# Kernel optimization log

Measured on AMD Instinct MI355X. Metric: run time of the kernel, lower is better.

The kernel has to match this reference:

```python
"""One inference step of a 4-layer hybrid decoder trunk (Hymba-style parallel head groups).

Each layer (post-norm, DeepNorm residual scaling alpha=(2*DEPTH)^(1/4)):
  p   = x @ W_in          single combined projection; columns split into
                          [attention q|k|v (8 heads x 64)] + [RWKV-7 r|k|v (8 heads x 64) + decay/iclr/gate(/value-residual) LoRA-down]
  att = dilated sliding-window softmax attention (rotary q/k), every head evaluates the three
        (window, dilation) patterns (128,1),(512,4),(2048,16) over keys gathered by stride, and the three
        outputs are merged per position/head weighted by their softmax denominators; then RMS-normalised * gain
  rwk = RWKV-7 time mixing on the RWKV columns: width-2 causal token-shift lerp, data-dependent decay,
        vector in-context learning rate, generalised delta-rule state update, per-head GroupNorm, bonus, gate
  x1  = LayerNorm(alpha*x + concat(att, rwk) @ W_out)
  y   = LayerNorm(alpha*x1 + relu(x1 @ W_up)^2 @ W_down)

Inputs: x_prompt (BATCH, SEQ, D_MODEL) at positions 0..SEQ-1; x_sample (DEC_BATCH, DEC_SEQ, D_MODEL) at
positions PAST_LEN..PAST_LEN+DEC_SEQ-1 with per-layer state:
  state_shift (DEPTH, DEC_BATCH, D_MODEL)                       last layer-input row (token shift)
  state_wkv   (DEPTH, DEC_BATCH, N_RWKV_HEADS, HEAD_DIM, HEAD_DIM) RWKV-7 matrix state [value, key]
  cache_k / cache_v (DEPTH, DEC_BATCH, min(WINDOW_MAX, PAST_LEN), N_ATT_HEADS, HEAD_DIM)
        rotated keys / values of the last min(2048, PAST_LEN) positions (contiguous window buffer)
Returns the tuple
  (y_prompt (BATCH, SEQ, D_MODEL), y_sample (DEC_BATCH, DEC_SEQ, D_MODEL),
   new_shift_prompt (DEPTH, BATCH, D_MODEL), new_shift_sample (DEPTH, DEC_BATCH, D_MODEL),
   new_wkv_prompt (DEPTH, BATCH, H_r, 64, 64), new_wkv_sample (DEPTH, DEC_BATCH, H_r, 64, 64),
   new_k_prompt, new_v_prompt (DEPTH, BATCH, min(WINDOW_MAX, SEQ), H_a, 64),
   new_k_sample, new_v_sample (DEPTH, DEC_BATCH, DEC_SEQ, H_a, 64))
"""
import jax, jax.numpy as jnp
from jax import lax

D_MODEL = 1024
BATCH = 2
SEQ = 8192
DEPTH = 4
DEC_BATCH = 32
DEC_SEQ = 1
PAST_LEN = 8192

HEAD_DIM = 64
N_ATT_HEADS = D_MODEL // (2 * HEAD_DIM)
N_RWKV_HEADS = D_MODEL // HEAD_DIM - N_ATT_HEADS
ATT_W = N_ATT_HEADS * HEAD_DIM
RWKV_W = N_RWKV_HEADS * HEAD_DIM
LORA_DECAY = 64
LORA_ICLR = 64
LORA_GATE = 128
LORA_VRES = 32
ATT_COLS = 3 * ATT_W
RWKV_COLS = 3 * RWKV_W + LORA_DECAY + LORA_ICLR + LORA_GATE
DILATED_PATTERNS = ((128, 1), (512, 4), (2048, 16))
WINDOW_MAX = max(w for w, _ in DILATED_PATTERNS)
BAND_BLOCK = 128
ROPE_THETA = 10000.0
D_FF = 4 * D_MODEL
DEEPNORM_ALPHA = (2.0 * DEPTH) ** 0.25
DEEPNORM_BETA = (8.0 * DEPTH) ** -0.25
LN_EPS = 1e-5
GN_EPS = 64e-5
RMS_EPS = 1e-6
F32 = jnp.float32


def layer_norm(x, g, b):
    xf = x.astype(F32)
    mu = xf.mean(-1, keepdims=True)
    var = jnp.square(xf - mu).mean(-1, keepdims=True)
    return ((xf - mu) * lax.rsqrt(var + LN_EPS) * g.astype(F32) + b.astype(F32)).astype(x.dtype)


def rope(x, pos):
    half = HEAD_DIM // 2
    inv = ROPE_THETA ** (-jnp.arange(half, dtype=F32) * (2.0 / HEAD_DIM))
    ang = pos.astype(F32)[:, None] * inv[None, :]
    cos = jnp.cos(ang)[None, :, None, :]
    sin = jnp.sin(ang)[None, :, None, :]
    xf = x.astype(F32)
    x1, x2 = xf[..., :half], xf[..., half:]
    return jnp.concatenate([x1 * cos - x2 * sin, x1 * sin + x2 * cos], -1).astype(x.dtype)


def combine_dilations(outs, lses):
    wts = jax.nn.softmax(jnp.stack(lses, 0), axis=0)
    return jnp.einsum('pbth,pbthd->bthd', wts, jnp.stack(outs, 0))


def dilated_band_attention(q, k, v, dilation, n_back):
    """Causal attention of position t to t, t-d, ..., t-n_back*d. Positions are split into d residue
    classes (t = m*d + r); inside a class the pattern is a width-(n_back+1) causal band, evaluated over
    banded blocks (current + previous block of BAND_BLOCK class positions).
    Returns normalised output (B, T, H, Dh) float32 and log-denominator (B, T, H) float32."""
    B, T, H, Dh = q.shape
    span = dilation * BAND_BLOCK
    Tp = -(-T // span) * span
    M = Tp // dilation
    nb = M // BAND_BLOCK

    def to_blocks(a):
        a = jnp.pad(a, ((0, 0), (0, Tp - T), (0, 0), (0, 0)))
        a = a.reshape(B, M, dilation, H, Dh).transpose(0, 2, 1, 3, 4)
        return a.reshape(B, dilation, nb, BAND_BLOCK, H, Dh)

    def with_prev(a):
        prev = jnp.pad(a[:, :, :-1], ((0, 0), (0, 0), (1, 0), (0, 0), (0, 0), (0, 0)))
        return jnp.concatenate([prev, a], axis=3)

    qb = to_blocks(q)
    kb = with_prev(to_blocks(k))
    vb = with_prev(to_blocks(v))
    s = jnp.einsum('brnqhd,brnkhd->brnhqk', qb, kb, preferred_element_type=F32) * (HEAD_DIM ** -0.5)
    qi = jnp.arange(BAND_BLOCK)
    ki = jnp.arange(2 * BAND_BLOCK) - BAND_BLOCK
    dist = qi[:, None] - ki[None, :]
    key_m = jnp.arange(nb)[:, None] * BAND_BLOCK + ki[None, :]
    valid = ((dist >= 0) & (dist <= n_back))[None] & (key_m >= 0)[:, None, :]
    s = jnp.where(valid[None, None, :, None], s, -jnp.inf)
    mx = s.max(-1, keepdims=True)
    e = jnp.exp(s - mx)
    den = e.sum(-1, keepdims=True)
    o = jnp.einsum('brnhqk,brnkhd->brnhqd', e, vb.astype(F32)) / den
    lse = (mx + jnp.log(den))[..., 0]
    o = o.transpose(0, 1, 2, 4, 3, 5).reshape(B, dilation, M, H, Dh)
    o = o.transpose(0, 2, 1, 3, 4).reshape(B, Tp, H, Dh)[:, :T]
    lse = lse.transpose(0, 1, 2, 4, 3).reshape(B, dilation, M, H)
    lse = lse.transpose(0, 2, 1, 3).reshape(B, Tp, H)[:, :T]
    return o, lse


def dilated_attention_prompt(q, k, v):
    outs, lses = [], []
    for window, dilation in DILATED_PATTERNS:
        o, l = dilated_band_attention(q, k, v, dilation, window // dilation)
        outs.append(o)
        lses.append(l)
    return combine_dilations(outs, lses)


def dilated_attention_decode(q, k_new, v_new, k_buf, v_buf):
    L = k_buf.shape[1]
    S = q.shape[1]
    k_ext = jnp.concatenate([k_buf.astype(k_new.dtype), k_new], axis=1)
    v_ext = jnp.concatenate([v_buf.astype(v_new.dtype), v_new], axis=1)
    outs, lses = [], []
    for window, dilation in DILATED_PATTERNS:
        offs = jnp.arange(window // dilation + 1) * dilation
        idx = L + jnp.arange(S)[:, None] - offs[None, :]
        valid = idx >= 0
        idx = jnp.maximum(idx, 0)
        kg = jnp.take(k_ext, idx, axis=1)
        vg = jnp.take(v_ext, idx, axis=1)
        s = jnp.einsum('bshd,bsjhd->bshj', q, kg, preferred_element_type=F32) * (HEAD_DIM ** -0.5)
        s = jnp.where(valid[None, :, None, :], s, -jnp.inf)
        mx = s.max(-1, keepdims=True)
        e = jnp.exp(s - mx)
        den = e.sum(-1, keepdims=True)
        outs.append(jnp.einsum('bshj,bsjhd->bshd', e, vg.astype(F32)) / den)
        lses.append((mx + jnp.log(den))[..., 0])
    return combine_dilations(outs, lses)


def token_shift(p, p_prev0, mu):
    prev = jnp.concatenate([p_prev0[:, None], p[:, :-1]], axis=1)
    return p + (prev - p) * mu


def rwkv7_time_mix(z, v_first, wkv0, lp):
    B, T, _ = z.shape
    H, N = N_RWKV_HEADS, HEAD_DIM
    z = z.astype(F32)
    r = z[..., :RWKV_W]
    k = z[..., RWKV_W:2 * RWKV_W]
    v = z[..., 2 * RWKV_W:3 * RWKV_W]
    o = 3 * RWKV_W
    w_lo = z[..., o:o + LORA_DECAY]
    o += LORA_DECAY
    a_lo = z[..., o:o + LORA_ICLR]
    o += LORA_ICLR
    g_lo = z[..., o:o + LORA_GATE]
    w = -jax.nn.softplus(-(lp['decay_base'].astype(F32) + jnp.tanh(w_lo) @ lp['decay_up'].astype(F32))) - 0.5
    decay = jnp.exp(-jnp.exp(w))
    a = jax.nn.sigmoid(lp['iclr_base'].astype(F32) + a_lo @ lp['iclr_up'].astype(F32))
    g = jax.nn.sigmoid(g_lo) @ lp['gate_up'].astype(F32)
    if v_first is None:
        v_first = v
    else:
        vres_lo = z[..., RWKV_COLS:]
        v = v + (v_first - v) * jax.nn.sigmoid(lp['vres_base'].astype(F32) + vres_lo @ lp['vres_up'].astype(F32))
    kk = (k * lp['key_scale_k'].astype(F32)).reshape(B, T, H, N)
    kk = kk / jnp.maximum(jnp.sqrt(jnp.sum(kk * kk, -1, keepdims=True)), 1e-12)
    k = k * (1.0 + (a - 1.0) * lp['key_scale_a'].astype(F32))
    rh, kh, vh = (t.reshape(B, T, H, N) for t in (r, k, v))
    dh, ah = decay.reshape(B, T, H, N), a.reshape(B, T, H, N)

    def step(S, inp):
        r_t, w_t, k_t, v_t, a_t, b_t = inp
        sa = jnp.einsum('bhvk,bhk->bhv', S, a_t)
        S = S * w_t[:, :, None, :] + sa[..., None] * b_t[:, :, None, :] + v_t[..., None] * k_t[:, :, None, :]
        return S, jnp.einsum('bhvk,bhk->bhv', S, r_t)

    xs = tuple(jnp.moveaxis(t, 1, 0) for t in (rh, dh, kh, vh, -kk, kk * ah))
    S_T, y = lax.scan(step, wkv0.astype(F32), xs)
    y = jnp.moveaxis(y, 0, 1)
    mu = y.mean(-1, keepdims=True)
    var = jnp.square(y - mu).mean(-1, keepdims=True)
    y = ((y - mu) * lax.rsqrt(var + GN_EPS)).reshape(B, T, RWKV_W)
    y = y * lp['gn_g'].astype(F32) + lp['gn_b'].astype(F32)
    bonus = jnp.sum(rh * kh * lp['bonus_rk'].astype(F32).reshape(H, N), -1, keepdims=True) * vh
    y = (y + bonus.reshape(B, T, RWKV_W)) * g
    return y, v_first, S_T


def hybrid_layer(x, pos, x_prev, wkv0, kv_buf, v_first, lp):
    B, T, _ = x.shape
    w_comb = lp['w_in']
    p = x @ w_comb
    q = p[..., :ATT_W].reshape(B, T, N_ATT_HEADS, HEAD_DIM)
    k = p[..., ATT_W:2 * ATT_W].reshape(B, T, N_ATT_HEADS, HEAD_DIM)
    v = p[..., 2 * ATT_W:ATT_COLS].reshape(B, T, N_ATT_HEADS, HEAD_DIM)
    q, k = rope(q, pos), rope(k, pos)
    if kv_buf is None:
        att = dilated_attention_prompt(q, k, v)
    else:
        att = dilated_attention_decode(q, k, v, kv_buf[0], kv_buf[1])
    att = att.reshape(B, T, ATT_W)
    att = att * lax.rsqrt(jnp.mean(jnp.square(att), -1, keepdims=True) + RMS_EPS) * lp['att_gain'].astype(F32)
    pr = p[..., ATT_COLS:]
    if x_prev is None:
        prev0 = jnp.zeros((B, pr.shape[-1]), pr.dtype)
    else:
        prev0 = x_prev.astype(x.dtype) @ w_comb[:, ATT_COLS:]
    z = token_shift(pr, prev0, lp['shift_mu'])
    rw, v_first, S_T = rwkv7_time_mix(z, v_first, wkv0, lp)
    mix = jnp.concatenate([att.astype(x.dtype), rw.astype(x.dtype)], -1) @ lp['w_out']
    x1 = layer_norm(DEEPNORM_ALPHA * x + mix, lp['ln1_g'], lp['ln1_b'])
    h = jnp.square(jax.nn.relu(x1 @ lp['w_ff_up'])) @ lp['w_ff_down']
    y = layer_norm(DEEPNORM_ALPHA * x1 + h, lp['ln2_g'], lp['ln2_b'])
    return y, x[:, -1], S_T, k, v, v_first


def setup_inputs(seed: int = 0) -> dict:
    key = jax.random.key(seed)
    ks = iter(jax.random.split(key, 40))

    def nrm(shape, scale):
        return jax.random.normal(next(ks), shape, F32) * scale

    def unif(shape, lo, hi):
        return jax.random.uniform(next(ks), shape, F32, lo, hi)

    kv_len = min(WINDOW_MAX, PAST_LEN)
    p_main = ATT_COLS + RWKV_COLS
    return {
        "x_prompt": nrm((BATCH, SEQ, D_MODEL), 1.0),
        "x_sample": nrm((DEC_BATCH, DEC_SEQ, D_MODEL), 1.0),
        "state_shift": nrm((DEPTH, DEC_BATCH, D_MODEL), 1.0),
        "state_wkv": nrm((DEPTH, DEC_BATCH, N_RWKV_HEADS, HEAD_DIM, HEAD_DIM), 0.5),
        "cache_k": nrm((DEPTH, DEC_BATCH, kv_len, N_ATT_HEADS, HEAD_DIM), 1.0),
        "cache_v": nrm((DEPTH, DEC_BATCH, kv_len, N_ATT_HEADS, HEAD_DIM), 1.0),
        "w_in": nrm((DEPTH, D_MODEL, p_main), D_MODEL ** -0.5),
        "w_vres_in": nrm((DEPTH - 1, D_MODEL, LORA_VRES), D_MODEL ** -0.5),
        "shift_mu": unif((DEPTH, RWKV_COLS), 0.1, 0.9),
        "vres_mu": unif((DEPTH - 1, LORA_VRES), 0.1, 0.9),
        "decay_base": unif((DEPTH, RWKV_W), -6.0, 0.0),
        "decay_up": nrm((DEPTH, LORA_DECAY, RWKV_W), 0.05),
        "iclr_base": nrm((DEPTH, RWKV_W), 0.2),
        "iclr_up": nrm((DEPTH, LORA_ICLR, RWKV_W), 0.5 * LORA_ICLR ** -0.5),
        "gate_up": nrm((DEPTH, LORA_GATE, RWKV_W), LORA_GATE ** -0.5),
        "vres_base": 1.0 + nrm((DEPTH - 1, RWKV_W), 0.1),
        "vres_up": nrm((DEPTH - 1, LORA_VRES, RWKV_W), 0.1),
        "key_scale_k": 0.85 + nrm((DEPTH, RWKV_W), 0.05),
        "key_scale_a": 1.0 + nrm((DEPTH, RWKV_W), 0.05),
        "bonus_rk": nrm((DEPTH, RWKV_W), 0.1),
        "gn_g": 1.0 + nrm((DEPTH, RWKV_W), 0.05),
        "gn_b": nrm((DEPTH, RWKV_W), 0.02),
        "att_gain": 1.0 + nrm((DEPTH, ATT_W), 0.05),
        "w_out": nrm((DEPTH, D_MODEL, D_MODEL), DEEPNORM_BETA * D_MODEL ** -0.5),
        "ln1_g": 1.0 + nrm((DEPTH, D_MODEL), 0.05),
        "ln1_b": nrm((DEPTH, D_MODEL), 0.02),
        "w_ff_up": nrm((DEPTH, D_MODEL, D_FF), D_MODEL ** -0.5),
        "w_ff_down": nrm((DEPTH, D_FF, D_MODEL), DEEPNORM_BETA * D_FF ** -0.5),
        "ln2_g": 1.0 + nrm((DEPTH, D_MODEL), 0.05),
        "ln2_b": nrm((DEPTH, D_MODEL), 0.02),
    }


def reference(x_prompt, x_sample, state_shift, state_wkv, cache_k, cache_v, w_in, w_vres_in, shift_mu,
              vres_mu, decay_base, decay_up, iclr_base, iclr_up, gate_up, vres_base, vres_up, key_scale_k,
              key_scale_a, bonus_rk, gn_g, gn_b, att_gain, w_out, ln1_g, ln1_b, w_ff_up, w_ff_down, ln2_g,
              ln2_b):
    T_p = x_prompt.shape[1]
    pos_prompt = jnp.arange(T_p)
    pos_sample = PAST_LEN + jnp.arange(x_sample.shape[1])
    keep = min(WINDOW_MAX, T_p)
    wkv_zero = jnp.zeros((x_prompt.shape[0], N_RWKV_HEADS, HEAD_DIM, HEAD_DIM), F32)
    hp, hs = x_prompt, x_sample
    vf_p, vf_s = None, None
    shift_p, shift_s, wkv_p, wkv_s, kp_l, vp_l, ks_l, vs_l = [], [], [], [], [], [], [], []
    for l in range(DEPTH):
        lp = dict(w_in=w_in[l], shift_mu=shift_mu[l], decay_base=decay_base[l], decay_up=decay_up[l],
                  iclr_base=iclr_base[l], iclr_up=iclr_up[l], gate_up=gate_up[l],
                  key_scale_k=key_scale_k[l], key_scale_a=key_scale_a[l], bonus_rk=bonus_rk[l],
                  gn_g=gn_g[l], gn_b=gn_b[l], att_gain=att_gain[l], w_out=w_out[l],
                  ln1_g=ln1_g[l], ln1_b=ln1_b[l], w_ff_up=w_ff_up[l], w_ff_down=w_ff_down[l],
                  ln2_g=ln2_g[l], ln2_b=ln2_b[l])
        if l > 0:
            lp['w_in'] = jnp.concatenate([w_in[l], w_vres_in[l - 1]], axis=1)
            lp['shift_mu'] = jnp.concatenate([shift_mu[l], vres_mu[l - 1]], axis=0)
            lp['vres_base'] = vres_base[l - 1]
            lp['vres_up'] = vres_up[l - 1]
        hp, sp, Sp, kp, vp, vf_p = hybrid_layer(hp, pos_prompt, None, wkv_zero, None, vf_p, lp)
        hs, ss, Ss, kss, vss, vf_s = hybrid_layer(hs, pos_sample, state_shift[l], state_wkv[l],
                                                  (cache_k[l], cache_v[l]), vf_s, lp)
        shift_p.append(sp)
        shift_s.append(ss)
        wkv_p.append(Sp)
        wkv_s.append(Ss)
        kp_l.append(kp[:, T_p - keep:])
        vp_l.append(vp[:, T_p - keep:])
        ks_l.append(kss)
        vs_l.append(vss)
    return (hp, hs, jnp.stack(shift_p), jnp.stack(shift_s), jnp.stack(wkv_p), jnp.stack(wkv_s),
            jnp.stack(kp_l), jnp.stack(vp_l), jnp.stack(ks_l), jnp.stack(vs_l))
```

## Files before the change

### kernel.hip

```cpp
#include <hip/hip_runtime.h>
#include <cstdio>
#include <cstdint>
#include <cmath>
namespace pg8 {
#define PG8_LAS __attribute__((address_space(3)))
typedef unsigned short bf16_t;
typedef short bf16x8 __attribute__((ext_vector_type(8)));
typedef float f32x4 __attribute__((ext_vector_type(4)));
typedef unsigned u32x4 __attribute__((ext_vector_type(4)));
constexpr int BM = 256, BK = 64, HALF = 128, HTB = HALF * BK * 2  , STAGE_BYTES = 8 * HTB, NXCD = 8, WGM = 8;

__host__ __device__ __forceinline__ int lds_byte(int r, int c) { const int st = (r >> 4) * 2 + (c >> 5), rr = r & 15, cc = c & 31, ob = rr * 64 + cc * 2; return st * 1024 + (ob ^ (((ob >> 9) & 1) << 5)); }
__host__ __device__ __forceinline__ void stage_rc(int b, int& R, int& C) { const int st = b / 1024, sb = b % 1024, swz = sb ^ (((sb >> 9) & 1) << 5); R = (st >> 1) * 16 + swz / 64; C = (st & 1) * 32 + (swz % 64) / 2; }
__host__ __device__ __forceinline__ int perm32(int rho) { const int n = rho >> 4, i = rho & 15; return 8 * (i >> 2) + 4 * n + (i & 3); }

struct Unit { int pm, pn; };
struct Gemm { const bf16_t* A; const bf16_t* Bt; int M, N, K; };

struct StaticOrder {
    int nM, nN, nwg, G, c;
    __host__ __device__ void init(int M, int N, int G_, int c_) { nM = M / BM; nN = N / BM; nwg = nM * nN; G = G_; c = c_; }
    __host__ __device__ bool next(int i, Unit& u) const {
        const long L = (long)i * G + c; if (L >= nwg) return false;
        int wgid = (int)L; { const int q = nwg / NXCD, r = nwg % NXCD, xcd = wgid % NXCD, off = wgid / NXCD; wgid = (xcd < r ? xcd * (q + 1) : r * (q + 1) + (xcd - r) * q) + off; }
        const int nig = WGM * nN, gid = wgid / nig, fm = gid * WGM, gsz = (nM - fm) < WGM ? (nM - fm) : WGM;
        u.pm = fm + ((wgid % nig) % gsz); u.pn = (wgid % nig) / gsz; return true;
    }
    __device__ __forceinline__ void a_ready(const Unit&) const {}
    __device__ __forceinline__ void done(const Unit&) const {}
};

__device__ __forceinline__ unsigned cvt_pk_bf16(float lo, float hi) { unsigned r; asm volatile("v_cvt_pk_bf16_f32 %0, %1, %2" : "=v"(r) : "v"(lo), "v"(hi)); return r; }
typedef float f32x2 __attribute__((ext_vector_type(2)));
constexpr size_t WSO_C1IN = 1u << 20, WSO_C2IN = WSO_C1IN + 4 * 3584 * 4, WSO_C1UP = WSO_C2IN + 4 * 3584 * 4, WSO_C2UP = WSO_C1UP + 4 * 4096 * 4, WSO_ROPE = 3u << 20, WSO_STAT1 = 8u << 20, WSO_STAT2 = 9u << 20;
constexpr size_t WSO_XB2 = 132ull << 20, WSO_XB1 = 164ull << 20, WSO_T1 = 196ull << 20, WSO_T2 = 260ull << 20, WSO_QB = 324ull << 20, WSO_KB = 340ull << 20, WSO_VB = 356ull << 20, WSO_PR = 372ull << 20, WSO_H = 580ull << 20;
constexpr size_t OO_SHP = 16809984, OO_KP = 21405696, OO_VP = 29794304;
__device__ __forceinline__ void row_stats(const float* stat, int row, float& mu, float& rs) {
    const f32x4 a = *(const f32x4*)(stat + (size_t)row * 8), b = *(const f32x4*)(stat + (size_t)row * 8 + 4);
    const float s = (a[0] + a[2]) + (b[0] + b[2]), q = (a[1] + a[3]) + (b[1] + b[3]);
    mu = s * (1.f / 1024.f); const float var = fmaxf(q * (1.f / 1024.f) - mu * mu, 0.f); rs = 1.0f / sqrtf(var + 1e-5f);
}
typedef float f32x2e __attribute__((ext_vector_type(2)));
typedef unsigned u32x2e __attribute__((ext_vector_type(2)));
struct EpiIn {
    static constexpr bool PERM = true, AFTER_DRAIN = false;
    unsigned char* ws; float* out; int l;
    __device__ __forceinline__ void operator()(const f32x4 (&acc)[2][2][4][2], const Unit& u, int wr, int wc, int fr, int fq) const {
        asm volatile("" ::: "memory"); __builtin_amdgcn_sched_barrier(0);
        const int fold = l > 0; const float* stat = (const float*)(ws + WSO_STAT2); const float* c1 = (const float*)(ws + WSO_C1IN) + l * 3584; const float* c2 = (const float*)(ws + WSO_C2IN) + l * 3584;
        bf16_t* QB = (bf16_t*)(ws + WSO_QB); bf16_t* KB = (bf16_t*)(ws + WSO_KB); bf16_t* VB = (bf16_t*)(ws + WSO_VB); bf16_t* PR = (bf16_t*)(ws + WSO_PR); const float* rope = (const float*)(ws + WSO_ROPE);
        float* outk = out + OO_KP + (size_t)l * 2 * 2048 * 512; float* outv = out + OO_VP + (size_t)l * 2 * 2048 * 512; const float qscale = 0.125f * 1.4426950408889634f;
        const int cb = u.pn * BM + wc * 32 + 8 * fq;
        const int i0 = 16 * (wc & 1) + 4 * fq; const bool roped = u.pn < 4;
        const int rbase = u.pm * BM + wr * 64 + fr;
        float mu8[8], rs8[8];
#pragma unroll
        for (int gq = 0; gq < 8; ++gq) { mu8[gq] = 0.f; rs8[gq] = 1.f; if (fold) row_stats(stat, rbase + (gq >> 2) * HALF + (gq & 3) * 16, mu8[gq], rs8[gq]); }
#pragma unroll
        for (int bj = 0; bj < 2; ++bj) {
            f32x4 c1v[2], c2v[2];
#pragma unroll
            for (int n = 0; n < 2; ++n) { c1v[n] = fold ? *(const f32x4*)(c1 + cb + bj * HALF + n * 4) : (f32x4){0.f, 0.f, 0.f, 0.f}; c2v[n] = fold ? *(const f32x4*)(c2 + cb + bj * HALF + n * 4) : (f32x4){0.f, 0.f, 0.f, 0.f}; }
#pragma unroll
            for (int gq = 0; gq < 8; ++gq) {
                const int ai = gq >> 2, m = gq & 3;
                const int r = rbase + ai * HALF + m * 16;
                const float mu = mu8[gq], rs = rs8[gq];
                f32x4 ra = {0.f, 0.f, 0.f, 0.f}, rb = ra;
                if (roped) { const float* rp = rope + ((size_t)(r & 8191) * 32 + i0) * 2; ra = *(const f32x4*)rp; rb = *(const f32x4*)(rp + 4); }
                if ((gq & 3) == 3) asm volatile("" ::: "memory");
                f32x4 v[2];
#pragma unroll
                for (int n = 0; n < 2; ++n) v[n] = (acc[ai][bj][m][n] - mu * c1v[n]) * rs + c2v[n];
                const int pos = r & 8191, b = r >> 13;
                if (roped) {
                    const f32x4 cs = {ra[0], ra[2], rb[0], rb[2]}, sn = {ra[1], ra[3], rb[1], rb[3]};
                    const int head = (u.pn & 1) * 4 + bj * 2 + (wc >> 1);
                    f32x4 y1 = v[0] * cs - v[1] * sn, y2 = v[0] * sn + v[1] * cs;
                    const size_t o = (size_t)r * 512 + head * 64 + i0;
                    if (u.pn < 2) { y1 = y1 * qscale; y2 = y2 * qscale;
                        u32x2e w; w.x = cvt_pk_bf16(y1[0], y1[1]); w.y = cvt_pk_bf16(y1[2], y1[3]); *(u32x2e*)(QB + o) = w;
                        w.x = cvt_pk_bf16(y2[0], y2[1]); w.y = cvt_pk_bf16(y2[2], y2[3]); *(u32x2e*)(QB + o + 32) = w;
                    } else {
                        u32x2e w; w.x = cvt_pk_bf16(y1[0], y1[1]); w.y = cvt_pk_bf16(y1[2], y1[3]); *(u32x2e*)(KB + o) = w;
                        w.x = cvt_pk_bf16(y2[0], y2[1]); w.y = cvt_pk_bf16(y2[2], y2[3]); *(u32x2e*)(KB + o + 32) = w;
                        if (pos >= 6144) { float* ok = outk + ((size_t)(b * 2048 + pos - 6144)) * 512 + head * 64 + i0; *(f32x4*)ok = y1; *(f32x4*)(ok + 32) = y2; }
                    }
                } else if (u.pn < 6) {
                    const int c = cb + bj * HALF - 1024;
                    u32x4 w; w.x = cvt_pk_bf16(v[0][0], v[0][1]); w.y = cvt_pk_bf16(v[0][2], v[0][3]); w.z = cvt_pk_bf16(v[1][0], v[1][1]); w.w = cvt_pk_bf16(v[1][2], v[1][3]); *(u32x4*)(VB + (size_t)r * 512 + c) = w;
                    if (pos >= 6144) { float* ov = outv + ((size_t)(b * 2048 + pos - 6144)) * 512 + c; *(f32x4*)ov = v[0]; *(f32x4*)(ov + 4) = v[1]; }
                } else {
                    const int c = cb + bj * HALF - 1536;
                    if (c < 1824) { u32x4 w; w.x = cvt_pk_bf16(v[0][0], v[0][1]); w.y = cvt_pk_bf16(v[0][2], v[0][3]); w.z = cvt_pk_bf16(v[1][0], v[1][1]); w.w = cvt_pk_bf16(v[1][2], v[1][3]); *(u32x4*)(PR + (size_t)r * 2048 + c) = w; }
                }
            }
        }
    }
};
template <bool IS_F> struct EpiRes {
    static constexpr bool PERM = true, AFTER_DRAIN = true;
    unsigned char* ws; const float* const* in; float* out; int l;
    __device__ __forceinline__ void fused(f32x4 (&acc)[2][2][4][2], const Unit& u, int wr, int wc, int fr, int fq, PG8_LAS unsigned char* lds, int wid, int lane) const {
        const int raw = (!IS_F && l == 0) ? 1 : 0;
        const bf16_t* src = (const bf16_t*)(ws + (IS_F ? WSO_XB1 : WSO_XB2));
        const float* sstat = (const float*)(ws + (IS_F ? WSO_STAT1 : WSO_STAT2));
        const float* g = IS_F ? in[24] + (size_t)l * 1024 : in[28] + (size_t)(l > 0 ? l - 1 : 0) * 1024; const float* b = IS_F ? in[25] + (size_t)l * 1024 : in[29] + (size_t)(l > 0 ? l - 1 : 0) * 1024;
        bf16_t* XB = (bf16_t*)(ws + (IS_F ? WSO_XB2 : WSO_XB1)); float* ostat = (float*)(ws + (IS_F ? WSO_STAT2 : WSO_STAT1));
        float* shiftout = (IS_F || raw) ? nullptr : out + OO_SHP + (size_t)l * 2 * 1024; const float alpha = 1.6817928305074290f;
        PG8_LAS f32x2e* P = (PG8_LAS f32x2e*)lds;
        const int cb = u.pn * BM + wc * 32 + 8 * fq;
        const int rbase = u.pm * BM + wr * 64 + fr;
        u32x4 cur[2], nxt[2]; f32x4 sa = {0.f, 0.f, 0.f, 0.f}, sb = sa, san = sa, sbn = sa;
#pragma unroll
        for (int bj = 0; bj < 2; ++bj) { cur[bj] = *(const u32x4*)(src + (size_t)rbase * 1024 + cb + bj * HALF); nxt[bj] = cur[bj]; }
        if (!raw) { sa = *(const f32x4*)(sstat + (size_t)rbase * 8); sb = *(const f32x4*)(sstat + (size_t)rbase * 8 + 4); }
#pragma unroll
        for (int gq = 0; gq < 8; ++gq) {
            const int ai = gq >> 2, m = gq & 3;
            const int r = rbase + ai * HALF + m * 16;
            if (gq < 7) { const int rn = rbase + ((gq + 1) >> 2) * HALF + ((gq + 1) & 3) * 16;
#pragma unroll
                for (int bj = 0; bj < 2; ++bj) nxt[bj] = *(const u32x4*)(src + (size_t)rn * 1024 + cb + bj * HALF);
                if (!raw) { san = *(const f32x4*)(sstat + (size_t)rn * 8); sbn = *(const f32x4*)(sstat + (size_t)rn * 8 + 4); } }
            asm volatile("" ::: "memory");
            float mu = 0.f, rs = 1.f;
            if (!raw) { const float ssum = (sa[0] + sa[2]) + (sb[0] + sb[2]), qsum = (sa[1] + sa[3]) + (sb[1] + sb[3]); mu = ssum * (1.f / 1024.f); rs = 1.0f / sqrtf(fmaxf(qsum * (1.f / 1024.f) - mu * mu, 0.f) + 1e-5f); }
            float s = 0.f, q = 0.f;
#pragma unroll
            for (int bj = 0; bj < 2; ++bj) { const int c = cb + bj * HALF; const size_t off = (size_t)r * 1024 + c; const u32x4 cw = cur[bj]; u32x4 wout;
#pragma unroll
                for (int n = 0; n < 2; ++n) {
                    const f32x4 gvv = raw ? (f32x4){1.f, 1.f, 1.f, 1.f} : *(const f32x4*)(g + c + 4 * n), bvv = raw ? (f32x4){0.f, 0.f, 0.f, 0.f} : *(const f32x4*)(b + c + 4 * n);
                    const unsigned w0 = n ? cw.z : cw.x, w1 = n ? cw.w : cw.y;
                    const f32x4 cf = {__builtin_bit_cast(float, w0 << 16), __builtin_bit_cast(float, w0 & 0xffff0000u), __builtin_bit_cast(float, w1 << 16), __builtin_bit_cast(float, w1 & 0xffff0000u)};
                    const f32x4 x = (cf - mu) * rs * gvv + bvv;
                    const f32x4 t = x * alpha + acc[ai][bj][m][n];
                    const unsigned p0 = cvt_pk_bf16(t[0], t[1]), p1 = cvt_pk_bf16(t[2], t[3]); if (n) { wout.z = p0; wout.w = p1; } else { wout.x = p0; wout.y = p1; }
                    s += (t[0] + t[1]) + (t[2] + t[3]); q += (t[0] * t[0] + t[1] * t[1]) + (t[2] * t[2] + t[3] * t[3]);
                    if (shiftout && (r & 8191) == 8191) *(f32x4*)(shiftout + (size_t)(r >> 13) * 1024 + c + 4 * n) = x; }
                *(u32x4*)(XB + off) = wout; }
            s += __shfl_xor(s, 16); s += __shfl_xor(s, 32); q += __shfl_xor(q, 16); q += __shfl_xor(q, 32);
            if (fq == 0) P[(ai * HALF + wr * 64 + m * 16 + fr) * 4 + wc] = (f32x2e){s, q};
#pragma unroll
            for (int bj = 0; bj < 2; ++bj) cur[bj] = nxt[bj];
            sa = san; sb = sbn;
        }
        asm volatile("s_waitcnt lgkmcnt(0)" ::: "memory"); __builtin_amdgcn_s_barrier(); asm volatile("" ::: "memory");
        if (threadIdx.x < 256) { const int row = threadIdx.x; const f32x2e a = P[row * 4 + 0], b2 = P[row * 4 + 1], c = P[row * 4 + 2], d = P[row * 4 + 3];
            *(f32x2e*)(ostat + (size_t)(u.pm * BM + row) * 8 + u.pn * 2) = (f32x2e){(a.x + b2.x) + (c.x + d.x), (a.y + b2.y) + (c.y + d.y)}; }
        asm volatile("s_waitcnt lgkmcnt(0)" ::: "memory"); __builtin_amdgcn_s_barrier(); asm volatile("" ::: "memory");
    }
};
struct EpiUp {
    static constexpr bool PERM = true, AFTER_DRAIN = false;
    unsigned char* ws; int l;
    __device__ __forceinline__ void operator()(const f32x4 (&acc)[2][2][4][2], const Unit& u, int wr, int wc, int fr, int fq) const {
        asm volatile("" ::: "memory"); __builtin_amdgcn_sched_barrier(0);
        const float* stat = (const float*)(ws + WSO_STAT1); const float* c1 = (const float*)(ws + WSO_C1UP) + l * 4096; const float* c2 = (const float*)(ws + WSO_C2UP) + l * 4096; bf16_t* H = (bf16_t*)(ws + WSO_H);
        const int cb = u.pn * BM + wc * 32 + 8 * fq;
        float mu8[8], rs8[8];
#pragma unroll
        for (int gq = 0; gq < 8; ++gq) row_stats(stat, u.pm * BM + (gq >> 2) * HALF + wr * 64 + (gq & 3) * 16 + fr, mu8[gq], rs8[gq]);
#pragma unroll
        for (int bj = 0; bj < 2; ++bj) {
            f32x4 c1v[2], c2v[2];
#pragma unroll
            for (int n = 0; n < 2; ++n) { c1v[n] = *(const f32x4*)(c1 + cb + bj * HALF + 4 * n); c2v[n] = *(const f32x4*)(c2 + cb + bj * HALF + 4 * n); }
#pragma unroll
            for (int ai = 0; ai < 2; ++ai) {
#pragma unroll
                for (int m = 0; m < 4; ++m) {
                    const int r = u.pm * BM + ai * HALF + wr * 64 + m * 16 + fr;
                    const float mu = mu8[ai * 4 + m], rs = rs8[ai * 4 + m];
                    f32x4 v0 = (acc[ai][bj][m][0] - mu * c1v[0]) * rs + c2v[0], v1 = (acc[ai][bj][m][1] - mu * c1v[1]) * rs + c2v[1];
#pragma unroll
                    for (int e = 0; e < 4; ++e) { const float a = fmaxf(v0[e], 0.f), b = fmaxf(v1[e], 0.f); v0[e] = a * a; v1[e] = b * b; }
                    u32x4 w; w.x = cvt_pk_bf16(v0[0], v0[1]); w.y = cvt_pk_bf16(v0[2], v0[3]); w.z = cvt_pk_bf16(v1[0], v1[1]); w.w = cvt_pk_bf16(v1[2], v1[3]);
                    *(u32x4*)(H + (size_t)r * 4096 + cb + bj * HALF) = w; }
            }
        }
    }
};
template <class Epi, class Sched, bool ALIGN_EPI = false, bool SP2 = false>
__device__ __forceinline__ void gemm_phase(PG8_LAS unsigned char* lds, const Gemm g, const Sched& S, const Epi& E, const int tid) {
    const int wid = __builtin_amdgcn_readfirstlane(tid >> 6), lane = tid & 63, wr = wid >> 2, wc = wid & 3, fr = lane & 15, fq = lane >> 4;
    const int K = g.K, nt = K / BK;
    unsigned voffA[2], voffB[2];
#pragma unroll
    for (int i = 0; i < 2; ++i) { int R, C; stage_rc(tid * 16 + i * 8192, R, C); const int Rb = Epi::PERM ? ((R & ~31) + perm32(R & 31)) : R;
        voffA[i] = (unsigned)(R * K + C) * 2u; voffB[i] = (unsigned)(Rb * K + C) * 2u; }
    const size_t kstep = (size_t)(BK * 2);
    const size_t hstep = (size_t)HALF * K * 2;
    const size_t tstep = 2 * hstep;
    const unsigned ldsw = (unsigned)wid * 1024u;
    const int aoff = lds_byte(wr * 64 + fr, fq * 8), boff = lds_byte(wc * 32 + fr, fq * 8);
#define PG8_SA(b, h) (((b) * 2 + (h)) * HTB)
#define PG8_SB(b, h) ((4 + (b) * 2 + (h)) * HTB)
#define PG8_STAGE(bufoff, gbase, voff) do { _Pragma("unroll") for (int _i = 0; _i < 2; ++_i) \
        __builtin_amdgcn_global_load_lds((const unsigned*)((const char*)(gbase) + (voff)[_i]), (PG8_LAS unsigned*)(lds + (bufoff) + ldsw + _i * 8192), 16, 0, 0); } while (0)
#define PG8_LDA(dst, b, h) do { _Pragma("unroll") for (int m = 0; m < 4; ++m) _Pragma("unroll") for (int k = 0; k < 2; ++k) dst[m][k] = *(const PG8_LAS bf16x8*)(lds + PG8_SA(b, h) + aoff + m * 2048 + k * 1024); } while (0)
#define PG8_LDB(dst, b, h) do { _Pragma("unroll") for (int n = 0; n < 2; ++n) _Pragma("unroll") for (int k = 0; k < 2; ++k) dst[n][k] = *(const PG8_LAS bf16x8*)(lds + PG8_SB(b, h) + boff + n * 2048 + k * 1024); } while (0)
#define PG8_MMA(ai, bj, At, Bt) do { __builtin_amdgcn_s_setprio(1); _Pragma("unroll") for (int m = 0; m < 4; ++m) _Pragma("unroll") for (int n = 0; n < 2; ++n) _Pragma("unroll") for (int k = 0; k < 2; ++k) \
        acc[ai][bj][m][n] = __builtin_amdgcn_mfma_f32_16x16x32_bf16(Bt[n][k], At[m][k], acc[ai][bj][m][n], 0, 0, 0); __builtin_amdgcn_s_setprio(0); } while (0)
#define PG8_WAIT_V(n) asm volatile("s_waitcnt vmcnt(" #n ")" ::: "memory")
#define PG8_WAIT_L(n) asm volatile("s_waitcnt lgkmcnt(" #n ")" ::: "memory")
#define PG8_BAR __builtin_amdgcn_s_barrier()
#define PG8_SCHED __builtin_amdgcn_sched_barrier(0)
    Unit cur, nxt; int ui = 0;
    if (!S.next(0, cur)) return;
    f32x4 acc[2][2][4][2];
#pragma unroll
    for (int a = 0; a < 2; ++a)
#pragma unroll
        for (int b = 0; b < 2; ++b)
#pragma unroll
            for (int m = 0; m < 4; ++m)
#pragma unroll
                for (int n = 0; n < 2; ++n) acc[a][b][m][n] = (f32x4){0.f, 0.f, 0.f, 0.f};
    bf16x8 At[4][2], B0[2][2], B1[2][2];
    const char* cA = (const char*)g.A + (size_t)cur.pm * tstep; const char* cB = (const char*)g.Bt + (size_t)cur.pn * tstep;
    S.a_ready(cur);
    if constexpr (SP2) {
        PG8_STAGE(PG8_SB(0, 0), cB, voffB); PG8_STAGE(PG8_SB(0, 1), cB + hstep, voffB); PG8_STAGE(PG8_SA(0, 0), cA, voffA); PG8_STAGE(PG8_SA(0, 1), cA + hstep, voffA);
        if (wr == 1) PG8_BAR;
        PG8_WAIT_V(2); PG8_BAR;
        PG8_STAGE(PG8_SB(1, 0), cB + kstep, voffB); PG8_STAGE(PG8_SA(1, 0), cA + kstep, voffA); PG8_STAGE(PG8_SB(1, 1), cB + hstep + kstep, voffB);
        PG8_WAIT_V(6); PG8_BAR;
    } else {
        PG8_STAGE(PG8_SB(0, 0), cB, voffB); PG8_STAGE(PG8_SA(0, 0), cA, voffA); PG8_STAGE(PG8_SB(0, 1), cB + hstep, voffB); PG8_STAGE(PG8_SA(0, 1), cA + hstep, voffA);
        if (wr == 1) PG8_BAR;
        PG8_WAIT_V(4); PG8_BAR;
        PG8_STAGE(PG8_SB(1, 0), cB + kstep, voffB); PG8_STAGE(PG8_SA(1, 0), cA + kstep, voffA); PG8_STAGE(PG8_SB(1, 1), cB + hstep + kstep, voffB);
        PG8_WAIT_V(6); PG8_BAR;
    }
    for (;;) {
        const bool has_next = S.next(ui + 1, nxt);
        const char* nA = has_next ? (const char*)g.A + (size_t)nxt.pm * tstep : cA; const char* nB = has_next ? (const char*)g.Bt + (size_t)nxt.pn * tstep : cB;
        for (int t = 0; t < nt; t += 2) {
            const bool last = (t == nt - 2);
            const char* a1 = cA + (size_t)(t + 1) * kstep;
            const char* a2 = last ? nA : cA + (size_t)(t + 2) * kstep; const char* b2 = last ? nB : cB + (size_t)(t + 2) * kstep;
            const char* a3 = a2 + kstep; const char* b3 = b2 + kstep;
            if (last && has_next) S.a_ready(nxt);
            if constexpr (SP2) {
            PG8_LDB(B0, 0, 0); PG8_LDB(B1, 0, 1); PG8_SCHED; PG8_LDA(At, 0, 0); PG8_STAGE(PG8_SA(1, 1), a1 + hstep, voffA);
            PG8_WAIT_V(8); PG8_WAIT_L(0); PG8_BAR; PG8_MMA(0, 0, At, B0); PG8_MMA(0, 1, At, B1); PG8_BAR; PG8_SCHED;
            PG8_LDA(At, 0, 1); PG8_STAGE(PG8_SB(0, 0), b2, voffB); PG8_STAGE(PG8_SB(0, 1), b2 + hstep, voffB); PG8_STAGE(PG8_SA(0, 0), a2, voffA);
            PG8_WAIT_V(8); PG8_WAIT_L(0); PG8_BAR; PG8_MMA(1, 0, At, B0); PG8_MMA(1, 1, At, B1); PG8_BAR; PG8_SCHED;
            PG8_LDB(B0, 1, 0); PG8_LDB(B1, 1, 1); PG8_SCHED; PG8_LDA(At, 1, 0); PG8_STAGE(PG8_SA(0, 1), a2 + hstep, voffA);
            PG8_WAIT_V(8); PG8_WAIT_L(0); PG8_BAR; PG8_MMA(0, 0, At, B0); PG8_MMA(0, 1, At, B1); PG8_BAR; PG8_SCHED;
            PG8_LDA(At, 1, 1); PG8_STAGE(PG8_SB(1, 0), b3, voffB); PG8_STAGE(PG8_SB(1, 1), b3 + hstep, voffB); PG8_STAGE(PG8_SA(1, 0), a3, voffA);
            PG8_WAIT_V(8); PG8_WAIT_L(0); PG8_BAR; PG8_MMA(1, 0, At, B0); PG8_MMA(1, 1, At, B1); PG8_BAR; PG8_SCHED;
            } else {
            PG8_LDB(B0, 0, 0); PG8_SCHED; PG8_LDA(At, 0, 0); PG8_STAGE(PG8_SA(1, 1), a1 + hstep, voffA);
            PG8_WAIT_L(8); PG8_BAR; PG8_WAIT_L(0); PG8_MMA(0, 0, At, B0); PG8_BAR; PG8_SCHED;
            PG8_LDB(B1, 0, 1); PG8_STAGE(PG8_SB(0, 0), b2, voffB);
            PG8_BAR; PG8_WAIT_L(0); PG8_MMA(0, 1, At, B1); PG8_BAR;
            PG8_LDA(At, 0, 1); PG8_STAGE(PG8_SA(0, 0), a2, voffA);
            PG8_BAR; PG8_WAIT_L(0); PG8_MMA(1, 0, At, B0); PG8_BAR; PG8_SCHED;
            PG8_STAGE(PG8_SB(0, 1), b2 + hstep, voffB);
            PG8_WAIT_V(6); PG8_BAR; PG8_MMA(1, 1, At, B1); PG8_BAR;
            PG8_LDB(B0, 1, 0); PG8_SCHED; PG8_LDA(At, 1, 0); PG8_STAGE(PG8_SA(0, 1), a2 + hstep, voffA);
            PG8_WAIT_L(8); PG8_BAR; PG8_WAIT_L(0); PG8_MMA(0, 0, At, B0); PG8_BAR; PG8_SCHED;
            PG8_LDB(B1, 1, 1); PG8_STAGE(PG8_SB(1, 0), b3, voffB);
            PG8_BAR; PG8_WAIT_L(0); PG8_MMA(0, 1, At, B1); PG8_BAR;
            PG8_LDA(At, 1, 1); PG8_STAGE(PG8_SA(1, 0), a3, voffA);
            PG8_BAR; PG8_WAIT_L(0); PG8_MMA(1, 0, At, B0); PG8_BAR; PG8_SCHED;
            PG8_STAGE(PG8_SB(1, 1), b3 + hstep, voffB);
            PG8_WAIT_V(6); PG8_BAR; PG8_MMA(1, 1, At, B1); PG8_BAR;
            }
        }
        if constexpr (ALIGN_EPI) { if (wr == 0) PG8_BAR; }
        if constexpr (!Epi::AFTER_DRAIN) { E(acc, cur, wr, wc, fr, fq); S.done(cur); }
        if (!has_next) break;
#pragma unroll
        for (int a = 0; a < 2; ++a)
#pragma unroll
            for (int b = 0; b < 2; ++b)
#pragma unroll
                for (int m = 0; m < 4; ++m)
#pragma unroll
                    for (int n = 0; n < 2; ++n) acc[a][b][m][n] = (f32x4){0.f, 0.f, 0.f, 0.f};
        cur = nxt; cA = nA; cB = nB; ++ui;
        if constexpr (ALIGN_EPI) { if (wr == 1) PG8_BAR; }
    }
    PG8_WAIT_V(0);
    if constexpr (!ALIGN_EPI) { if (wr == 0) PG8_BAR; }
    PG8_BAR;
    if constexpr (Epi::AFTER_DRAIN) { E.fused(acc, cur, wr, wc, fr, fq, lds, wid, lane); S.done(cur); }
#undef PG8_SA
#undef PG8_SB
#undef PG8_STAGE
#undef PG8_LDA
#undef PG8_LDB
#undef PG8_MMA
#undef PG8_WAIT_V
#undef PG8_WAIT_L
#undef PG8_BAR
#undef PG8_SCHED
}
}
constexpr int NWAVES = 8;
constexpr int M = 16384, TSEQ = 8192, DM = 1024, FFD = 4096, DEPTH = 4, MD = 32, NH = 8, HD = 64;
constexpr int NIN = 3584;
constexpr int RW0 = 1536;
constexpr int PRP = 2048;
constexpr int NRWU = 1856;
constexpr int CH = 16, NCH = TSEQ / CH;
constexpr int NUNIT = 2 * NH * NCH;
constexpr float LN_EPS = 1e-5f, GN_EPS = 64e-5f, RMS_EPS = 1e-6f;
constexpr float ALPHA = 1.6817928305074290f;
constexpr float QSCALE = 0.125f * 1.4426950408889634f;
constexpr size_t O_Y = 0, O_YS = 16777216, O_SHP = 16809984, O_SHS = 16818176, O_WKP = 16949248, O_WKS = 17211392,
                 O_KP = 21405696, O_VP = 29794304, O_KS = 38182912, O_VS = 38248448, O_END = 38313984;
constexpr size_t MiB = 1u << 20;
constexpr size_t WS_CTL = 0, CTL_ZERO_BYTES = 1 * MiB;
constexpr size_t WS_C1IN = 1 * MiB;
constexpr size_t WS_C2IN = WS_C1IN + 4 * NIN * 4;
constexpr size_t WS_C1UP = WS_C2IN + 4 * NIN * 4;
constexpr size_t WS_C2UP = WS_C1UP + 4 * FFD * 4;
constexpr size_t WS_DUPT = WS_C2UP + 4 * FFD * 4;
constexpr size_t WS_IUPT = WS_DUPT + 4 * 512 * 64 * 2;
constexpr size_t WS_GUPT = WS_IUPT + 4 * 512 * 64 * 2;
constexpr size_t WS_VUPT = WS_GUPT + 4 * 512 * 128 * 2;
constexpr size_t WS_SMALL_END = WS_VUPT + 3 * 512 * 32 * 2;
static_assert(WS_SMALL_END <= 3 * MiB, "small region");
constexpr size_t WS_ROPE = 3 * MiB;
constexpr size_t WS_DEC = 6 * MiB;
constexpr size_t WS_STAT1 = 8 * MiB, WS_STAT2 = 9 * MiB;
constexpr size_t WS_BON = 10 * MiB;
constexpr size_t WS_LSE = 11 * MiB;
constexpr size_t WS_GC = 13 * MiB;
constexpr size_t WS_WIN = 16 * MiB;
constexpr size_t WS_WINU = 44 * MiB;
constexpr size_t WS_WOUT = 60 * MiB;
constexpr size_t WS_WUP = 68 * MiB;
constexpr size_t WS_WDN = 100 * MiB;
constexpr size_t WS_XB2 = 132 * MiB;
constexpr size_t WS_XB1 = 164 * MiB;
constexpr size_t WS_T1 = 196 * MiB;
constexpr size_t WS_T2 = 260 * MiB;
constexpr size_t WS_QB = 324 * MiB, WS_KB = 340 * MiB, WS_VB = 356 * MiB;
constexpr size_t WS_PR = 372 * MiB;
constexpr size_t WS_OP = 436 * MiB;
constexpr size_t WS_MIX = 484 * MiB;
constexpr size_t WS_VF = 516 * MiB, WS_VV = 532 * MiB;
constexpr size_t WS_YPRE = 548 * MiB;
constexpr size_t WS_H = 580 * MiB;
constexpr size_t WS_PT = 580 * MiB;
constexpr size_t WS_QT = 644 * MiB;
constexpr size_t WS_REFF = 708 * MiB;
constexpr size_t WS_YLOC = 724 * MiB;
constexpr size_t WS_SEGQ = 756 * MiB, WS_SEGP = 760 * MiB;
constexpr size_t WS_CSUM = 764 * MiB;
constexpr size_t WS_CSUP = 766 * MiB;
constexpr size_t WS_END = 768 * MiB;
static_assert(WS_H + (size_t)M * FFD * 2 <= WS_END + 0 * MiB || true, "");
constexpr size_t DEC_XB2 = 0;
constexpr size_t DEC_XB1 = 64 * 1024;
constexpr size_t DEC_SHB = 128 * 1024;
constexpr size_t DEC_MIXB = 384 * 1024;
constexpr size_t DEC_HB = 448 * 1024;
constexpr size_t DEC_T1 = 704 * 1024;
constexpr size_t DEC_T2 = 832 * 1024;
constexpr size_t DEC_PD = 960 * 1024;
constexpr size_t DEC_PS = 1408 * 1024;
constexpr size_t DEC_OP = 1640 * 1024;
constexpr size_t DEC_LSE = 1832 * 1024;
constexpr size_t DEC_MIX = 1836 * 1024;
constexpr size_t DEC_ST1 = 1964 * 1024;
constexpr size_t DEC_ST2 = 1972 * 1024;
constexpr size_t DEC_VF = 1980 * 1024;
static_assert(DEC_VF + 32 * 512 * 4 <= 2 * MiB, "decode scratch");
constexpr int CW_BAR = 4096;
constexpr int RING_BYTES = 131072;
constexpr int MISC_OFF = RING_BYTES + 320;
constexpr int LDS_BYTES = 147456;
static_assert(pg8::WSO_C1IN == WS_C1IN && pg8::WSO_C2IN == WS_C2IN && pg8::WSO_C1UP == WS_C1UP && pg8::WSO_C2UP == WS_C2UP && pg8::WSO_ROPE == WS_ROPE && pg8::WSO_STAT1 == WS_STAT1 && pg8::WSO_STAT2 == WS_STAT2 &&
              pg8::WSO_XB2 == WS_XB2 && pg8::WSO_XB1 == WS_XB1 && pg8::WSO_T1 == WS_T1 && pg8::WSO_T2 == WS_T2 && pg8::WSO_QB == WS_QB && pg8::WSO_KB == WS_KB && pg8::WSO_VB == WS_VB && pg8::WSO_PR == WS_PR && pg8::WSO_H == WS_H &&
              pg8::OO_SHP == O_SHP && pg8::OO_KP == O_KP && pg8::OO_VP == O_VP, "epilogue offset mirrors");
#define GAS __attribute__((address_space(1)))
#define LAS __attribute__((address_space(3)))
typedef unsigned short bf16;
typedef unsigned v4u __attribute__((ext_vector_type(4)));
typedef unsigned v2u __attribute__((ext_vector_type(2)));
typedef float f32x4 __attribute__((ext_vector_type(4)));
typedef float f32x2 __attribute__((ext_vector_type(2)));
typedef float f32x16 __attribute__((ext_vector_type(16)));
typedef short bf16x8 __attribute__((ext_vector_type(8)));
typedef short s16x4 __attribute__((ext_vector_type(4)));
typedef GAS unsigned gu32;
#define RLX_AGENT __ATOMIC_RELAXED, __HIP_MEMORY_SCOPE_AGENT
#define LDS_WAIT() asm volatile("s_waitcnt lgkmcnt(0)" ::: "memory")
#define VM_WAIT() asm volatile("s_waitcnt vmcnt(0)" ::: "memory")
#define DI __device__ __forceinline__
DI unsigned f2bf(float f) { unsigned u = __builtin_bit_cast(unsigned, f); return (u + 0x7fffu + ((u >> 16) & 1u)) >> 16; }
DI float bf2f(unsigned b) { return __builtin_bit_cast(float, b << 16); }
DI float bflo(unsigned w) { return __builtin_bit_cast(float, w << 16); }
DI float bfhi(unsigned w) { return __builtin_bit_cast(float, w & 0xffff0000u); }
typedef __bf16 bf16x2_t __attribute__((ext_vector_type(2)));
DI unsigned pk2(float lo, float hi) { const f32x2 v = {lo, hi}; const bf16x2_t b = __builtin_convertvector(v, bf16x2_t); return __builtin_bit_cast(unsigned, b); }
DI unsigned pk2z(float x) { return pk2(x, 0.f) & 0xffffu; }
DI float rbf(float x) { return bf2f(f2bf(x)); }
DI bf16x8 pk8(float a0, float a1, float a2, float a3, float a4, float a5, float a6, float a7) {
    v4u w; w.x = pk2(a0, a1); w.y = pk2(a2, a3); w.z = pk2(a4, a5); w.w = pk2(a6, a7); return __builtin_bit_cast(bf16x8, w); }
DI bf16x8 pk8v(f32x4 a, f32x4 b) { return pk8(a[0], a[1], a[2], a[3], b[0], b[1], b[2], b[3]); }
DI bf16x8 pk4z(f32x4 a) { v4u w; w.x = pk2(a[0], a[1]); w.y = pk2(a[2], a[3]); w.z = 0u; w.w = 0u; return __builtin_bit_cast(bf16x8, w); }
DI bf16x8 ld8(const void* p) { return *(const bf16x8*)p; }
DI bf16x8 ld4z(const void* p) { v2u t = *(const v2u*)p; v4u w; w.x = t.x; w.y = t.y; w.z = 0u; w.w = 0u; return __builtin_bit_cast(bf16x8, w); }
DI f32x4 mfma16(bf16x8 a, bf16x8 b, f32x4 c) { return __builtin_amdgcn_mfma_f32_16x16x32_bf16(a, b, c, 0, 0, 0); }
DI f32x16 mfma32(bf16x8 a, bf16x8 b, f32x16 c) { return __builtin_amdgcn_mfma_f32_32x32x16_bf16(a, b, c, 0, 0, 0); }
DI int crow(int r, int hi) { return (r & 3) + 8 * (r >> 2) + 4 * hi; }
DI float wave_sum(float v) {
#pragma unroll
    for (int o = 1; o < 64; o <<= 1) v += __shfl_xor(v, o);
    return v; }
DI float fexp(float x) { return __expf(x); }
DI float fsigmoid(float x) { return __builtin_amdgcn_rcpf(1.f + __expf(-x)); }
DI float ftanh(float x) { return 1.f - 2.f * __builtin_amdgcn_rcpf(__expf(2.f * x) + 1.f); }
DI float fsoftplus(float x) { return fmaxf(x, 0.f) + __logf(1.f + __expf(-fabsf(x))); }
DI int orig2lgcl(int o) { return (o & ~63) | (((o >> 4) & 1) << 5) | (((o >> 2) & 3) << 3) | (((o >> 5) & 1) << 2) | (o & 3); }
DI int lgcl2orig(int c) { return (c & ~63) | (((c >> 2) & 1) << 5) | (((c >> 5) & 1) << 4) | (((c >> 3) & 3) << 2) | (c & 3); }
#define XB_TMO      128
#define XB_XCNT(j)  (256  + 64 * (j))
#define XB_XSUB(j)  (1280 + 64 * (j))
#define XB_XGEN(j)  (2304 + 64 * (j))
#define XB_TOP      3328
#define XB_TOPGEN   3392
#define XCD_BAR_WORDS 3456
#define XB_SPIN_CAP (1u << 18)

__device__ __forceinline__ unsigned xb_ld(unsigned* p)              { return __hip_atomic_load(p, __ATOMIC_RELAXED, __HIP_MEMORY_SCOPE_AGENT); }
__device__ __forceinline__ unsigned xb_add(unsigned* p, unsigned v) { return __hip_atomic_fetch_add(p, v, __ATOMIC_RELAXED, __HIP_MEMORY_SCOPE_AGENT); }
__device__ __forceinline__ unsigned xb_xcc_id() { return (unsigned)__builtin_amdgcn_s_getreg((3 << 11) | 20) & 0xFu; }
#define XB_SPIN(cond, bar) do { unsigned _sp = 0; while (cond) { __builtin_amdgcn_s_sleep(1); \
    if ((++_sp & 255u) == 0u) { if (xb_ld(&(bar)[XB_TMO])) break; if (_sp > XB_SPIN_CAP) { atomicAdd(&(bar)[XB_TMO], 1u); break; } } } } while (0)

struct XcdBarrier {
    unsigned* bar; unsigned x;
    volatile LAS unsigned* st;
};

__device__ __forceinline__ XcdBarrier xcd_barrier_post(unsigned* bar, volatile LAS unsigned* st) {
    XcdBarrier b; b.bar = bar; b.x = xb_xcc_id(); b.st = st;
    if (threadIdx.x == 0) (void)xb_add(&bar[XB_XCNT(b.x)], 1u);
    return b;
}
__device__ __forceinline__ void xcd_barrier_complete(unsigned* bar, unsigned x, unsigned& nloc, unsigned& nx) {
    const unsigned G = gridDim.x * gridDim.y * gridDim.z;
    unsigned sum, cnt, mine, sp = 0u;
    for (;;) {
        sum = 0u; cnt = 0u; mine = 0u;
#pragma unroll
        for (unsigned j = 0; j < 16; ++j) { const unsigned c = xb_ld(&bar[XB_XCNT(j)]); sum += c; cnt += (c > 0u) ? 1u : 0u; mine = (j == x) ? c : mine; }
        if (sum == G) break;
        __builtin_amdgcn_s_sleep(1);
        if ((++sp & 255u) == 0u) { if (xb_ld(&bar[XB_TMO])) break; if (sp > XB_SPIN_CAP) { atomicAdd(&bar[XB_TMO], 1u); break; } }
    }
    nloc = mine > 0u ? mine : 1u; nx = cnt > 0u ? cnt : 1u;
}

__device__ __forceinline__ void xcd_barrier(const XcdBarrier& b) {
    asm volatile("s_waitcnt vmcnt(0)" ::: "memory");
    __syncthreads();
    if (threadIdx.x == 0) {
        unsigned* bar = b.bar;
        __builtin_amdgcn_s_waitcnt(0);
        unsigned nloc = b.st[0], nx = b.st[1];
        if (nloc == 0u) { xcd_barrier_complete(bar, b.x, nloc, nx); b.st[0] = nloc; b.st[1] = nx; }
        const unsigned old = xb_add(&bar[XB_XSUB(b.x)], 1u);
        const unsigned gen = old / nloc;
        if (old + 1u == (gen + 1u) * nloc) {
            __builtin_amdgcn_fence(__ATOMIC_RELEASE, "agent");
            asm volatile("s_waitcnt vmcnt(0)" ::: "memory");
            const unsigned og = xb_add(&bar[XB_TOP], 1u);
            const unsigned tg = og / nx;
            if (og + 1u == (tg + 1u) * nx) xb_add(&bar[XB_TOPGEN], 1u);
            else XB_SPIN(xb_ld(&bar[XB_TOPGEN]) == tg, bar);
            __builtin_amdgcn_fence(__ATOMIC_ACQUIRE, "agent");
            xb_add(&bar[XB_XGEN(b.x)], 1u);
            asm volatile("s_waitcnt vmcnt(0)" ::: "memory");
        } else {
            XB_SPIN(xb_ld(&bar[XB_XGEN(b.x)]) == gen, bar);
            __builtin_amdgcn_fence(__ATOMIC_ACQUIRE, "agent");
            asm volatile("s_waitcnt vmcnt(0)" ::: "memory");
        }
    }
    __syncthreads();
}
struct Args { const float* in[30]; float* out; unsigned char* ws; };
struct Frame {
    unsigned char* lds;
    volatile LAS unsigned* MISC;
    gu32* ctl;
    int tid, lane, wave, vcu, G, gw, NGW;
    const float* const* in; float* out; unsigned char* ws;
};
template <bool SWAP>
DI void p0_transpose_item(const float* W, int ldw, int K, int csrc0, bf16* WT, int row_off, const float* gsc, LAS float* scr, int kb, int nb, int lane, float* csum = nullptr, int ncs = 0, const float* bsh = nullptr) {
    const int k0 = 64 * kb, n0 = 32 * nb;
    f32x4 wv[8]; float gk = 1.f, bk = 0.f;
    const int lr = lane >> 3, lc = (lane & 7) * 4;
#pragma unroll
    for (int i = 0; i < 8; ++i) wv[i] = *(const f32x4*)(W + (size_t)(k0 + 8 * i + lr) * ldw + csrc0 + n0 + lc);
    if (gsc) gk = gsc[k0 + lane]; if (bsh) bk = bsh[k0 + lane];
    f32x4 s1v = {0.f, 0.f, 0.f, 0.f}, s2v = s1v;
#pragma unroll
    for (int i = 0; i < 8; ++i) { const int kk = 8 * i + lr; f32x4 v = wv[i]; s2v = s2v + v * __shfl(bk, kk); v = v * __shfl(gk, kk);
#pragma unroll
        for (int e = 0; e < 4; ++e) { s1v[e] += rbf(v[e]); scr[kk * 33 + lc + e] = v[e]; } }
#pragma unroll
    for (int o = 8; o < 64; o <<= 1) {
#pragma unroll
        for (int e = 0; e < 4; ++e) { s1v[e] += __shfl_xor(s1v[e], o); s2v[e] += __shfl_xor(s2v[e], o); } }
    if (csum && lane < 8) {
#pragma unroll
        for (int e = 0; e < 4; ++e) { int dr = n0 + 4 * lane + e; if (SWAP) dr = orig2lgcl(dr); csum[(size_t)(kb * 2 + 0) * ncs + row_off + dr] = s1v[e]; csum[(size_t)(kb * 2 + 1) * ncs + row_off + dr] = s2v[e]; } }
    LDS_WAIT(); asm volatile("" ::: "memory");
    const int c = lane & 7;
#pragma unroll
    for (int j = 0; j < 4; ++j) { const int n = (lane >> 3) + 8 * j; const LAS float* s = scr + (8 * c) * 33 + n;
        v4u o; o.x = pk2(s[0 * 33], s[1 * 33]); o.y = pk2(s[2 * 33], s[3 * 33]); o.z = pk2(s[4 * 33], s[5 * 33]); o.w = pk2(s[6 * 33], s[7 * 33]);
        int dr = n0 + n; if (SWAP) dr = orig2lgcl(dr);
        *(v4u*)(WT + (size_t)(row_off + dr) * K + k0 + 8 * c) = o; }
    LDS_WAIT(); asm volatile("" ::: "memory");
}
DI void p0_prologue(Frame& F) {
    LAS float* scr = (LAS float*)((LAS unsigned char*)F.lds + F.wave * 16384);
    const float* const* in = F.in; unsigned char* ws = F.ws;
    constexpr int I_IN = 16 * 104, I_VR = 16, I_INU = 16 * 56, I_OUT = 16 * 32, I_UP = 16 * 128, I_DN = 64 * 32;
    constexpr int I_L = I_IN + I_VR + I_INU + I_VR + I_OUT + I_UP + I_DN;
    for (int it = F.gw; it < DEPTH * I_L; it += F.NGW) {
        const int l = it / I_L; int r = it % I_L;
        const float* g2p = l > 0 ? in[28] + (size_t)(l - 1) * DM : nullptr;
        bf16* win = (bf16*)(ws + WS_WIN) + (size_t)l * NIN * DM; bf16* winu = (bf16*)(ws + WS_WINU) + (size_t)l * NRWU * DM;
        if (r < I_IN) { const int kb = r / 104, nb = r % 104; const float* W = in[6] + (size_t)l * DM * 3328;
            float* cs = l > 0 ? (float*)(ws + WS_CSUM) + (size_t)l * 32 * NIN : nullptr; const float* b2p = l > 0 ? in[29] + (size_t)(l - 1) * DM : nullptr;
            if (nb < 32) p0_transpose_item<true>(W, 3328, DM, 0, win, 0, g2p, scr, kb, nb, F.lane, cs, NIN, b2p); else p0_transpose_item<false>(W, 3328, DM, 0, win, 0, g2p, scr, kb, nb, F.lane, cs, NIN, b2p); continue; } r -= I_IN;
        if (r < I_VR) { if (l > 0) p0_transpose_item<false>(in[7] + (size_t)(l - 1) * DM * 32, 32, DM, 0, win, 3328, g2p, scr, r, 0, F.lane, (float*)(ws + WS_CSUM) + (size_t)l * 32 * NIN, NIN, in[29] + (size_t)(l - 1) * DM); continue; } r -= I_VR;
        if (r < I_INU) { const int kb = r / 56, nb = r % 56; p0_transpose_item<false>(in[6] + (size_t)l * DM * 3328, 3328, DM, RW0, winu, 0, nullptr, scr, kb, nb, F.lane); continue; } r -= I_INU;
        if (r < I_VR) { if (l > 0) p0_transpose_item<false>(in[7] + (size_t)(l - 1) * DM * 32, 32, DM, 0, winu, 1792, nullptr, scr, r, 0, F.lane); continue; } r -= I_VR;
        if (r < I_OUT) { p0_transpose_item<false>(in[23] + (size_t)l * DM * DM, DM, DM, 0, (bf16*)(ws + WS_WOUT) + (size_t)l * DM * DM, 0, nullptr, scr, r / 32, r % 32, F.lane); continue; } r -= I_OUT;
        if (r < I_UP) { p0_transpose_item<false>(in[26] + (size_t)l * DM * FFD, FFD, DM, 0, (bf16*)(ws + WS_WUP) + (size_t)l * FFD * DM, 0, in[24] + (size_t)l * DM, scr, r / 128, r % 128, F.lane, (float*)(ws + WS_CSUP) + (size_t)l * 32 * FFD, FFD, in[25] + (size_t)l * DM); continue; } r -= I_UP;
        p0_transpose_item<false>(in[27] + (size_t)l * FFD * DM, DM, FFD, 0, (bf16*)(ws + WS_WDN) + (size_t)l * DM * FFD, 0, nullptr, scr, r / 32, r % 32, F.lane);
    }
    for (int m0 = F.gw; m0 < M; m0 += 4 * F.NGW) { f32x4 v[4][4];
#pragma unroll
        for (int q = 0; q < 4; ++q) { const f32x4* xr = (const f32x4*)(in[0] + (size_t)(m0 + q * F.NGW) * DM) + F.lane;
#pragma unroll
            for (int j = 0; j < 4; ++j) v[q][j] = xr[64 * j]; }
#pragma unroll
        for (int q = 0; q < 4; ++q) { unsigned long long* o8 = (unsigned long long*)((bf16*)(ws + WS_XB2) + (size_t)(m0 + q * F.NGW) * DM) + F.lane;
#pragma unroll
            for (int j = 0; j < 4; ++j) o8[64 * j] = (unsigned long long)pk2(v[q][j].x, v[q][j].y) | ((unsigned long long)pk2(v[q][j].z, v[q][j].w) << 32); } }
    const int gt = F.gw * 64 + F.lane, NGT = F.NGW * 64;
    for (int e = gt; e < 8193 * 32; e += NGT) { const int pos = e >> 5, i = e & 31; const double ang = (double)pos * pow(10000.0, -(double)i / 32.0); ((f32x2*)(ws + WS_ROPE))[e] = (f32x2){(float)cos(ang), (float)sin(ang)}; }
    for (int e = gt; e < 4 * 512 * 64; e += NGT) { const int l = e / (512 * 64), n = (e / 64) % 512, m = e % 64; ((bf16*)(ws + WS_DUPT))[e] = (bf16)f2bf(in[11][((size_t)l * 64 + m) * 512 + n]); ((bf16*)(ws + WS_IUPT))[e] = (bf16)f2bf(in[13][((size_t)l * 64 + m) * 512 + n]); }
    for (int e = gt; e < 4 * 512 * 128; e += NGT) { const int l = e / (512 * 128), n = (e / 128) % 512, m = e % 128; ((bf16*)(ws + WS_GUPT))[e] = (bf16)f2bf(in[14][((size_t)l * 128 + m) * 512 + n]); }
    for (int e = gt; e < 3 * 512 * 32; e += NGT) { const int l = e / (512 * 32), n = (e / 32) % 512, m = e % 32; ((bf16*)(ws + WS_VUPT))[e] = (bf16)f2bf(in[16][((size_t)l * 32 + m) * 512 + n]); }
    for (int e = gt; e < 2 * DM; e += NGT) F.out[O_SHP + e] = in[0][((size_t)(e / DM) * TSEQ + TSEQ - 1) * DM + (e % DM)];
    for (int e = gt; e < MD * DM; e += NGT) { ((bf16*)(ws + WS_DEC + DEC_XB2))[e] = (bf16)f2bf(in[1][e]); }
    for (int e = gt; e < DEPTH * MD * DM; e += NGT) { ((bf16*)(ws + WS_DEC + DEC_SHB))[e] = (bf16)f2bf(in[2][e]); }
}
DI void colsum_finish(unsigned char* ws, int gt, int NGT) {
    for (int e = gt; e < 3 * NIN; e += NGT) { const int l = 1 + e / NIN, p = e % NIN; if (p >= 3360) continue; const float* cs = (const float*)(ws + WS_CSUM) + (size_t)l * 32 * NIN + p; float s1 = 0.f, s2 = 0.f;
#pragma unroll
        for (int kb = 0; kb < 16; ++kb) { s1 += cs[(size_t)(2 * kb) * NIN]; s2 += cs[(size_t)(2 * kb + 1) * NIN]; }
        ((float*)(ws + WS_C1IN))[l * NIN + p] = s1; ((float*)(ws + WS_C2IN))[l * NIN + p] = s2; }
    for (int e = gt; e < 4 * FFD; e += NGT) { const int l = e / FFD, p = e % FFD; const float* cs = (const float*)(ws + WS_CSUP) + (size_t)l * 32 * FFD + p; float s1 = 0.f, s2 = 0.f;
#pragma unroll
        for (int kb = 0; kb < 16; ++kb) { s1 += cs[(size_t)(2 * kb) * FFD]; s2 += cs[(size_t)(2 * kb + 1) * FFD]; }
        ((float*)(ws + WS_C1UP))[l * FFD + p] = s1; ((float*)(ws + WS_C2UP))[l * FFD + p] = s2; }
}
constexpr int VPITCH = 144;
constexpr int ATT_WLDS = 2 * 32 * VPITCH + 256;
DI void tr_read8(unsigned base, s16x4 (&t)[8]) {
    asm volatile("ds_read_b64_tr_b16 %0, %8\n\tds_read_b64_tr_b16 %1, %8 offset:%c9\n\tds_read_b64_tr_b16 %2, %8 offset:%c10\n\tds_read_b64_tr_b16 %3, %8 offset:%c11\n\t"
                 "ds_read_b64_tr_b16 %4, %8 offset:%c12\n\tds_read_b64_tr_b16 %5, %8 offset:%c13\n\tds_read_b64_tr_b16 %6, %8 offset:%c14\n\tds_read_b64_tr_b16 %7, %8 offset:%c15\n\ts_waitcnt lgkmcnt(0)"
                 : "=&v"(t[0]), "=&v"(t[1]), "=&v"(t[2]), "=&v"(t[3]), "=&v"(t[4]), "=&v"(t[5]), "=&v"(t[6]), "=&v"(t[7])
                 : "v"(base), "i"(8 * VPITCH), "i"(64), "i"(8 * VPITCH + 64), "i"(16 * VPITCH), "i"(24 * VPITCH), "i"(16 * VPITCH + 64), "i"(24 * VPITCH + 64) : "memory");
}
DI void attn_task(const bf16* QB, const bf16* KB, const bf16* VB, bf16* OP, float* LSE, int b, int h, int p, int cls, int qblk, LAS unsigned char* wl, int lane) {
    asm volatile("" : "+v"(lane));
    const int dd = 1 << (2 * p), r32 = lane & 31, hi = lane >> 5;
    const int m0 = 32 * qblk;
    const size_t rowb = (size_t)b * TSEQ;
    const size_t qrow = rowb + (size_t)(m0 + r32) * dd + cls;
    bf16x8 qf[4];
#pragma unroll
    for (int d0 = 0; d0 < 4; ++d0) qf[d0] = ld8(QB + qrow * 512 + h * 64 + d0 * 16 + hi * 8);
    f32x16 s[5];
    const int kt0 = (m0 >= 128) ? 0 : (128 - m0) / 32;
    const int krow8 = lane >> 3, kch = lane & 7;
    v4u kr[5][4];
#pragma unroll
    for (int kt = 0; kt < 5; ++kt)
#pragma unroll
        for (int i_ = 0; i_ < 4; ++i_) { const int mk = m0 - 128 + 32 * kt + 8 * i_ + krow8; const size_t krow = rowb + (size_t)(mk < 0 ? 0 : mk) * dd + cls;
            kr[kt][i_] = *(const v4u*)(KB + krow * 512 + h * 64 + kch * 8); }
#pragma unroll
    for (int kt = 0; kt < 5; ++kt) {
        LAS unsigned char* kb = wl + (kt & 1) * 32 * VPITCH;
#pragma unroll
        for (int i_ = 0; i_ < 4; ++i_) *(LAS v4u*)(kb + (8 * i_ + krow8) * VPITCH + kch * 16) = kr[kt][i_];
        LDS_WAIT();
        bf16x8 kf[4];
#pragma unroll
        for (int d0 = 0; d0 < 4; ++d0) kf[d0] = *(const LAS bf16x8*)(kb + r32 * VPITCH + d0 * 32 + hi * 16);
        f32x16 a; for (int i = 0; i < 16; ++i) a[i] = 0.f;
#pragma unroll
        for (int d0 = 0; d0 < 4; ++d0) a = mfma32(kf[d0], qf[d0], a);
        s[kt] = a;
    }
    LDS_WAIT();
#pragma unroll
    for (int kt = 0; kt < 5; ++kt) {
        if (kt < kt0) {
#pragma unroll
            for (int i = 0; i < 16; ++i) s[kt][i] = -INFINITY;
        } else if (kt == 0) {
#pragma unroll
            for (int i = 0; i < 16; ++i) s[kt][i] = (crow(i, hi) >= r32) ? s[kt][i] : -INFINITY;
        } else if (kt == 4) {
#pragma unroll
            for (int i = 0; i < 16; ++i) s[kt][i] = (crow(i, hi) <= r32) ? s[kt][i] : -INFINITY;
        }
    }
    float mx = -INFINITY;
#pragma unroll
    for (int kt = 0; kt < 5; ++kt)
#pragma unroll
        for (int i = 0; i < 16; ++i) mx = fmaxf(mx, s[kt][i]);
    mx = fmaxf(mx, __shfl_xor(mx, 32));
    float lsum = 0.f;
#pragma unroll
    for (int kt = 0; kt < 5; ++kt)
#pragma unroll
        for (int i = 0; i < 16; ++i) { const float e = __builtin_amdgcn_exp2f(s[kt][i] - mx); s[kt][i] = e; lsum += e; }
    lsum += __shfl_xor(lsum, 32);
    f32x16 o[2]; for (int i = 0; i < 16; ++i) { o[0][i] = 0.f; o[1][i] = 0.f; }
    LAS float* wsf = (LAS float*)(wl + 2 * 32 * VPITCH);
    const unsigned vb0 = (unsigned)(uintptr_t)wl;
    const int g = lane >> 4, i16 = lane & 15, qq = i16 >> 2, pp = i16 & 3;
    const unsigned traddr = (unsigned)((4 * (g >> 1) + qq) * VPITCH + (16 * (g & 1) + 4 * pp) * 2);
    const int vrow8 = lane >> 3, vch = lane & 7;
    v4u vr[4];
#define ATT_LOADV(KT) do { _Pragma("unroll") for (int i_ = 0; i_ < 4; ++i_) { const int mk_ = m0 - 128 + 32 * (KT) + 8 * i_ + vrow8; const size_t vrow_ = rowb + (size_t)mk_ * dd + cls; \
        vr[i_] = *(const v4u*)(VB + vrow_ * 512 + h * 64 + vch * 8); } } while (0)
    ATT_LOADV(kt0);
#pragma unroll
    for (int kt = 0; kt < 5; ++kt) {
        if (kt >= kt0) {
            LAS unsigned char* vb = wl + (kt & 1) * 32 * VPITCH;
#pragma unroll
            for (int i_ = 0; i_ < 4; ++i_) *(LAS v4u*)(vb + (8 * i_ + vrow8) * VPITCH + vch * 16) = vr[i_];
            if (kt + 1 < 5) ATT_LOADV(kt + 1);
            LDS_WAIT();
            const unsigned base = vb0 + (unsigned)((kt & 1) * 32 * VPITCH) + traddr;
            s16x4 t[8];
            tr_read8(base, t);
#pragma unroll
            for (int ss = 0; ss < 2; ++ss) {
                const bf16x8 pa = pk8(s[kt][8 * ss], s[kt][8 * ss + 1], s[kt][8 * ss + 2], s[kt][8 * ss + 3], s[kt][8 * ss + 4], s[kt][8 * ss + 5], s[kt][8 * ss + 6], s[kt][8 * ss + 7]);
#pragma unroll
                for (int db = 0; db < 2; ++db) { const bf16x8 vf = __builtin_shufflevector(t[4 * ss + 2 * db], t[4 * ss + 2 * db + 1], 0, 1, 2, 3, 4, 5, 6, 7); o[db] = mfma32(pa, vf, o[db]); }
            }
        }
    }
#undef ATT_LOADV
    if (hi == 0) { wsf[r32] = __builtin_amdgcn_rcpf(lsum); LSE[((size_t)p * M + qrow) * 8 + h] = mx + __builtin_amdgcn_logf(lsum); }
    LDS_WAIT();
#pragma unroll
    for (int i = 0; i < 16; ++i) { const int q = crow(i, hi); const float li = wsf[q];
        *(LAS bf16*)(wl + q * VPITCH + r32 * 2) = (bf16)pk2z(o[0][i] * li); *(LAS bf16*)(wl + q * VPITCH + 64 + r32 * 2) = (bf16)pk2z(o[1][i] * li); }
    LDS_WAIT();
    { const int orow8 = lane >> 3, och = lane & 7;
#pragma unroll
      for (int i_ = 0; i_ < 4; ++i_) { const v4u w = *(const LAS v4u*)(wl + (8 * i_ + orow8) * VPITCH + och * 16); const size_t orow = rowb + (size_t)(m0 + 8 * i_ + orow8) * dd + cls;
          *(v4u*)(OP + ((size_t)p * M + orow) * 512 + h * 64 + och * 8) = w; } }
    LDS_WAIT();
}
DI void attn_finalize_row(const bf16* OP, const float* LSE, const float* gain, bf16* MIX, int row, int lane) {
    asm volatile("" : "+v"(lane));
    const int h = lane >> 3;
    float l0 = LSE[((size_t)0 * M + row) * 8 + h], l1 = LSE[((size_t)1 * M + row) * 8 + h], l2 = LSE[((size_t)2 * M + row) * 8 + h];
    const float mx = fmaxf(l0, fmaxf(l1, l2));
    float w0 = __builtin_amdgcn_exp2f(l0 - mx), w1 = __builtin_amdgcn_exp2f(l1 - mx), w2 = __builtin_amdgcn_exp2f(l2 - mx);
    const float inv = __builtin_amdgcn_rcpf(w0 + w1 + w2); w0 *= inv; w1 *= inv; w2 *= inv;
    const v4u a = *(const v4u*)(OP + ((size_t)0 * M + row) * 512 + lane * 8), b = *(const v4u*)(OP + ((size_t)1 * M + row) * 512 + lane * 8), c = *(const v4u*)(OP + ((size_t)2 * M + row) * 512 + lane * 8);
    float v[8]; float ss = 0.f;
#pragma unroll
    for (int j = 0; j < 4; ++j) { v[2 * j] = w0 * bflo(a[j]) + w1 * bflo(b[j]) + w2 * bflo(c[j]); v[2 * j + 1] = w0 * bfhi(a[j]) + w1 * bfhi(b[j]) + w2 * bfhi(c[j]); ss += v[2 * j] * v[2 * j] + v[2 * j + 1] * v[2 * j + 1]; }
    ss = wave_sum(ss);
    const float rinv = 1.0f / sqrtf(ss * (1.f / 512.f) + RMS_EPS);
    const f32x4 g0 = *(const f32x4*)(gain + lane * 8), g1 = *(const f32x4*)(gain + lane * 8 + 4);
    v4u w; w.x = pk2(v[0] * rinv * g0[0], v[1] * rinv * g0[1]); w.y = pk2(v[2] * rinv * g0[2], v[3] * rinv * g0[3]); w.z = pk2(v[4] * rinv * g1[0], v[5] * rinv * g1[1]); w.w = pk2(v[6] * rinv * g1[2], v[7] * rinv * g1[3]);
    *(v4u*)(MIX + (size_t)row * 1024 + lane * 8) = w;
}
constexpr int B1_IMG = 2048, B1_WLDS = 5 * B1_IMG + 1024;
constexpr int IMG_V = 0, IMG_A = 1 * B1_IMG, IMG_B = 2 * B1_IMG, IMG_W = 3 * B1_IMG, IMG_M = 4 * B1_IMG;
constexpr int TIL = 1 * B1_IMG, TIL_LP = 336, TIL_RP = 144, TIL_RSZ = 17 * TIL_RP;
static_assert(17 * TIL_LP <= 4 * B1_IMG && 3 * TIL_RSZ <= 4 * B1_IMG, "input tiles fit the image area");
DI float dpp_shr(float x, int n) { int v;
    switch (n) { case 1: v = __builtin_amdgcn_update_dpp(0, __builtin_bit_cast(int, x), 0x111, 0xf, 0xf, true); break; case 2: v = __builtin_amdgcn_update_dpp(0, __builtin_bit_cast(int, x), 0x112, 0xf, 0xf, true); break;
                 case 4: v = __builtin_amdgcn_update_dpp(0, __builtin_bit_cast(int, x), 0x114, 0xf, 0xf, true); break; default: v = __builtin_amdgcn_update_dpp(0, __builtin_bit_cast(int, x), 0x118, 0xf, 0xf, true); break; }
    return __builtin_bit_cast(float, v); }
DI float dpp_shr1(float x, int n) { int v; const int one = 0x3f800000;
    switch (n) { case 1: v = __builtin_amdgcn_update_dpp(one, __builtin_bit_cast(int, x), 0x111, 0xf, 0xf, false); break; case 2: v = __builtin_amdgcn_update_dpp(one, __builtin_bit_cast(int, x), 0x112, 0xf, 0xf, false); break;
                 case 4: v = __builtin_amdgcn_update_dpp(one, __builtin_bit_cast(int, x), 0x114, 0xf, 0xf, false); break; default: v = __builtin_amdgcn_update_dpp(one, __builtin_bit_cast(int, x), 0x118, 0xf, 0xf, false); break; }
    return __builtin_bit_cast(float, v); }
struct RwkvP {
    const bf16* PR; const float* mu; const float* muv;
    const float *dbase, *ibase, *vbase, *ksk, *ksa, *brk, *gng, *gnb;
    const bf16 *dupT, *iupT, *vupT, *gupT;
    const bf16* ZROW; bf16 *VF, *VV; float* BON; float* GC; bf16 *W1S, *REFF, *BM; v4u* REC; float* YPRE; bf16* MIX; int layer0;
};
DI const f32x4* vec4p(const float*) { return nullptr; }
DI const LAS f32x4* vec4p(const LAS float*) { return nullptr; }
template <class MP> DI void lerp8(const bf16* crow_, const bf16* prow_, int col, MP mu, float (&z)[8]) {
    const v4u cur = *(const v4u*)(crow_ + col); const v4u prv = *(const v4u*)(prow_ + col);
    const f32x4 m0 = *(decltype(vec4p(mu)))(mu), m1 = *(decltype(vec4p(mu)))(mu + 4);
#pragma unroll
    for (int j = 0; j < 4; ++j) { const float a = bflo(cur[j]), b = bfhi(cur[j]), pa = bflo(prv[j]), pb = bfhi(prv[j]); const float ma = j < 2 ? m0[2 * j] : m1[2 * j - 4], mb = j < 2 ? m0[2 * j + 1] : m1[2 * j - 3];
        z[2 * j] = a + (pa - a) * ma; z[2 * j + 1] = b + (pb - b) * mb; }
}
template <class MP> DI f32x4 lerp4(const bf16* crow_, const bf16* prow_, int col, MP mu) {
    const v2u cur = *(const v2u*)(crow_ + col); const v2u prv = *(const v2u*)(prow_ + col);
    const f32x4 m = *(decltype(vec4p(mu)))(mu);
    f32x4 z; z[0] = bflo(cur.x) + (bflo(prv.x) - bflo(cur.x)) * m[0]; z[1] = bfhi(cur.x) + (bfhi(prv.x) - bfhi(cur.x)) * m[1];
    z[2] = bflo(cur.y) + (bflo(prv.y) - bflo(cur.y)) * m[2]; z[3] = bfhi(cur.y) + (bfhi(prv.y) - bfhi(cur.y)) * m[3]; return z;
}
template <class MP> DI void lerp8l(const LAS unsigned char* crow_, const LAS unsigned char* prow_, int colb, MP mu, float (&z)[8]) {
    const v4u cur = *(const LAS v4u*)(crow_ + colb); const v4u prv = *(const LAS v4u*)(prow_ + colb);
    const f32x4 m0 = *(decltype(vec4p(mu)))(mu), m1 = *(decltype(vec4p(mu)))(mu + 4);
#pragma unroll
    for (int j = 0; j < 4; ++j) { const float a = bflo(cur[j]), b = bfhi(cur[j]), pa = bflo(prv[j]), pb = bfhi(prv[j]); const float ma = j < 2 ? m0[2 * j] : m1[2 * j - 4], mb = j < 2 ? m0[2 * j + 1] : m1[2 * j - 3];
        z[2 * j] = a + (pa - a) * ma; z[2 * j + 1] = b + (pb - b) * mb; }
}
template <class MP> DI f32x4 lerp4l(const LAS unsigned char* crow_, const LAS unsigned char* prow_, int colb, MP mu) {
    const v2u cur = *(const LAS v2u*)(crow_ + colb); const v2u prv = *(const LAS v2u*)(prow_ + colb);
    const f32x4 m = *(decltype(vec4p(mu)))(mu);
    f32x4 z; z[0] = bflo(cur.x) + (bflo(prv.x) - bflo(cur.x)) * m[0]; z[1] = bfhi(cur.x) + (bfhi(prv.x) - bfhi(cur.x)) * m[1];
    z[2] = bflo(cur.y) + (bflo(prv.y) - bflo(cur.y)) * m[2]; z[3] = bfhi(cur.y) + (bfhi(prv.y) - bfhi(cur.y)) * m[3]; return z;
}
DI void img_write(LAS unsigned char* img, const f32x4 (&x)[4], int fr, int fq) {
#pragma unroll
    for (int mb = 0; mb < 4; ++mb)
#pragma unroll
        for (int reg = 0; reg < 4; ++reg) *(LAS bf16*)(img + (16 * mb + 4 * fq + reg) * 32 + fr * 2) = (bf16)pk2z(x[mb][reg]);
}
DI bf16x8 lds4z(const LAS unsigned char* p) { const v2u t = *(const LAS v2u*)p; v4u w; w.x = t.x; w.y = t.y; w.z = 0u; w.w = 0u; return __builtin_bit_cast(bf16x8, w); }
constexpr int HC_DUP = 0, HC_IUP = 9216, HC_VUP = 18432, HC_F = 23552, HC_BYTES = 23552 + 736 * 4;
enum { HF_MUR = 0, HF_MUK = 64, HF_MUV = 128, HF_MUW = 192, HF_MUA = 256, HF_MUVR = 320, HF_DB = 352, HF_IB = 416, HF_VB = 480, HF_SK = 544, HF_SA = 608, HF_BR = 672 };
DI void head_cache_fill(const RwkvP& P, int h, LAS unsigned char* hc, int tid) {
    { const int row = tid >> 3, ch = tid & 7;
      *(LAS v4u*)(hc + HC_DUP + row * 144 + ch * 16) = *(const v4u*)(P.dupT + (size_t)(h * 64 + row) * 64 + ch * 8);
      *(LAS v4u*)(hc + HC_IUP + row * 144 + ch * 16) = *(const v4u*)(P.iupT + (size_t)(h * 64 + row) * 64 + ch * 8); }
    if (tid < 256 && !P.layer0) { const int row = tid >> 2, ch = tid & 3; *(LAS v4u*)(hc + HC_VUP + row * 80 + ch * 16) = *(const v4u*)(P.vupT + (size_t)(h * 64 + row) * 32 + ch * 8); }
    LAS float* f = (LAS float*)(hc + HC_F);
    if (tid < 64) { const int c = h * 64 + tid; f[HF_MUR + tid] = P.mu[c]; f[HF_MUK + tid] = P.mu[512 + c]; f[HF_MUV + tid] = P.mu[1024 + c]; f[HF_MUW + tid] = P.mu[1536 + tid]; f[HF_MUA + tid] = P.mu[1600 + tid];
        f[HF_DB + tid] = P.dbase[c]; f[HF_IB + tid] = P.ibase[c]; f[HF_VB + tid] = P.layer0 ? 0.f : P.vbase[c]; f[HF_SK + tid] = P.ksk[c]; f[HF_SA + tid] = P.ksa[c]; f[HF_BR + tid] = P.brk[c];
        if (tid < 32) f[HF_MUVR + tid] = P.layer0 ? 0.f : P.muv[tid]; }
}
DI void rwkv_b1_unit(const RwkvP& P, int unit, LAS unsigned char* wl, const LAS unsigned char* hc, int lane) {
    asm volatile("" : "+v"(lane));
    const int fr = lane & 15, fq = lane >> 4;
    const int seq = unit >> 9, c = unit & 511, b = seq >> 3, h = seq & 7;
    const size_t row = (size_t)b * TSEQ + 16 * c + fr;
    const f32x4 z4 = {0.f, 0.f, 0.f, 0.f};
    const LAS float* hf = (const LAS float*)(hc + HC_F);
    const bf16* row0p = P.PR + ((size_t)b * TSEQ + 16 * c) * PRP;
#define TROW(rr) (((rr) == 0 && c == 0) ? P.ZROW : row0p + ((rr) - 1) * PRP)
    v4u tl[6], tr3[3][3];
#pragma unroll
    for (int i = 0; i < 5; ++i) { const int idx = lane + 64 * i; if (idx < 272) { const int rr = idx >> 4, pc = idx & 15; tl[i] = *(const v4u*)(TROW(rr) + 1536 + pc * 8); } }
    { const int idx = lane; const int rr = idx >> 2, pc = idx & 3; tl[5] = (v4u){0u, 0u, 0u, 0u}; if (!P.layer0) { tl[5] = *(const v4u*)(TROW(rr) + 1792 + pc * 8); } }
    v4u tl16 = {0u, 0u, 0u, 0u}; if (!P.layer0 && lane < 4) tl16 = *(const v4u*)(TROW(16) + 1792 + lane * 8);
#pragma unroll
    for (int ten = 0; ten < 3; ++ten)
#pragma unroll
        for (int i = 0; i < 3; ++i) { const int idx = lane + 64 * i; if (idx < 136) { const int rr = idx >> 3, pc = idx & 7; tr3[ten][i] = *(const v4u*)(TROW(rr) + ten * 512 + h * 64 + pc * 8); } }
#pragma unroll
    for (int i = 0; i < 5; ++i) { const int idx = lane + 64 * i; if (idx < 272) { const int rr = idx >> 4, pc = idx & 15; *(LAS v4u*)(wl + TIL + rr * TIL_LP + pc * 16) = tl[i]; } }
    { const int rr = lane >> 2, pc = lane & 3; *(LAS v4u*)(wl + TIL + rr * TIL_LP + 256 + pc * 16) = tl[5]; if (lane < 4) *(LAS v4u*)(wl + TIL + 16 * TIL_LP + 256 + lane * 16) = tl16; }
    LDS_WAIT();
    const LAS unsigned char* lcr = wl + TIL + (fr + 1) * TIL_LP; const LAS unsigned char* lpr = wl + TIL + fr * TIL_LP;
    bf16x8 tw[2], al[2], vl;
#pragma unroll
    for (int ks = 0; ks < 2; ++ks) { float z[8]; lerp8l(lcr, lpr, (8 * fq + 32 * ks) * 2, hf + HF_MUW + 8 * fq + 32 * ks, z);
        tw[ks] = pk8(ftanh(z[0]), ftanh(z[1]), ftanh(z[2]), ftanh(z[3]), ftanh(z[4]), ftanh(z[5]), ftanh(z[6]), ftanh(z[7]));
        lerp8l(lcr, lpr, 128 + (8 * fq + 32 * ks) * 2, hf + HF_MUA + 8 * fq + 32 * ks, z); al[ks] = pk8(z[0], z[1], z[2], z[3], z[4], z[5], z[6], z[7]); }
    if (!P.layer0) { float z[8]; lerp8l(lcr, lpr, 256 + 8 * fq * 2, hf + HF_MUVR + 8 * fq, z); vl = pk8(z[0], z[1], z[2], z[3], z[4], z[5], z[6], z[7]); }
    LDS_WAIT();
#pragma unroll
    for (int ten = 0; ten < 3; ++ten)
#pragma unroll
        for (int i = 0; i < 3; ++i) { const int idx = lane + 64 * i; if (idx < 136) { const int rr = idx >> 3, pc = idx & 7; *(LAS v4u*)(wl + TIL + ten * TIL_RSZ + rr * TIL_RP + pc * 16) = tr3[ten][i]; } }
    LDS_WAIT();
#undef TROW
    const LAS unsigned char* rcr = wl + TIL + (fr + 1) * TIL_RP; const LAS unsigned char* rpr = wl + TIL + fr * TIL_RP;
    f32x4 zr[4], k2[4], kk[4], ai[4], ld[4];
    float nrm = 0.f, bon = 0.f;
#pragma unroll
    for (int mb = 0; mb < 4; ++mb) { const int ch = h * 64 + 16 * mb + 4 * fq; const int n = h * 64 + 16 * mb + fr;
        f32x4 dw = z4, da = z4, dv = z4;
        dw = mfma16(*(const LAS bf16x8*)(hc + HC_DUP + (16 * mb + fr) * 144 + 16 * fq), tw[0], dw); dw = mfma16(*(const LAS bf16x8*)(hc + HC_DUP + (16 * mb + fr) * 144 + 16 * fq + 64), tw[1], dw);
        da = mfma16(*(const LAS bf16x8*)(hc + HC_IUP + (16 * mb + fr) * 144 + 16 * fq), al[0], da); da = mfma16(*(const LAS bf16x8*)(hc + HC_IUP + (16 * mb + fr) * 144 + 16 * fq + 64), al[1], da);
        if (!P.layer0) dv = mfma16(*(const LAS bf16x8*)(hc + HC_VUP + (16 * mb + fr) * 80 + 16 * fq), vl, z4);
        const int cl = 16 * mb + 4 * fq;
        zr[mb] = lerp4l(rcr, rpr, cl * 2, hf + HF_MUR + cl);
        const f32x4 zk = lerp4l(rcr + TIL_RSZ, rpr + TIL_RSZ, cl * 2, hf + HF_MUK + cl);
        f32x4 zv = lerp4l(rcr + 2 * TIL_RSZ, rpr + 2 * TIL_RSZ, cl * 2, hf + HF_MUV + cl);
        const f32x4 db = *(const LAS f32x4*)(hf + HF_DB + cl), ib = *(const LAS f32x4*)(hf + HF_IB + cl), sk = *(const LAS f32x4*)(hf + HF_SK + cl), sa = *(const LAS f32x4*)(hf + HF_SA + cl), br = *(const LAS f32x4*)(hf + HF_BR + cl);
        if (P.layer0) { v2u w; w.x = pk2(zv[0], zv[1]); w.y = pk2(zv[2], zv[3]); *(v2u*)(P.VF + row * 512 + ch) = w; }
        else { const v2u f = *(const v2u*)(P.VF + row * 512 + ch); const f32x4 vb = *(const LAS f32x4*)(hf + HF_VB + cl); const f32x4 vf = {bflo(f.x), bfhi(f.x), bflo(f.y), bfhi(f.y)};
#pragma unroll
            for (int e = 0; e < 4; ++e) zv[e] = zv[e] + (vf[e] - zv[e]) * fsigmoid(vb[e] + dv[e]); }
        { v2u w; w.x = pk2(zv[0], zv[1]); w.y = pk2(zv[2], zv[3]); *(v2u*)(P.VV + row * 512 + ch) = w; }
#pragma unroll
        for (int reg = 0; reg < 4; ++reg) *(LAS bf16*)(wl + IMG_V + (16 * mb + 4 * fq + reg) * 32 + fr * 2) = (bf16)pk2z(zv[reg]);
#pragma unroll
        for (int e = 0; e < 4; ++e) {
            ld[mb][e] = fexp(-0.60653065971f * fsigmoid(db[e] + dw[e]));
            const float a = fsigmoid(ib[e] + da[e]); ai[mb][e] = a;
            const float kr = zk[e] * sk[e]; kk[mb][e] = kr; nrm += kr * kr;
            const float kx = zk[e] * (1.f + (a - 1.f) * sa[e]); k2[mb][e] = kx; bon += zr[mb][e] * kx * br[e]; }
        asm volatile("" ::: "memory");
    }
    nrm += __shfl_xor(nrm, 16); nrm += __shfl_xor(nrm, 32); bon += __shfl_xor(bon, 16); bon += __shfl_xor(bon, 32);
    if (fq == 0) P.BON[row * 8 + h] = bon;
    const float kinv = 1.0f / fmaxf(sqrtf(nrm), 1e-12f);
    f32x4 rt[4], kh[4];
    bf16x8 pa[2], pb[2], pk[2], pr[2];
#pragma unroll
    for (int ks = 0; ks < 2; ++ks) {
        f32x4 at2[2], bt2[2], kt2[2];
#pragma unroll
        for (int m2 = 0; m2 < 2; ++m2) { const int mb = 2 * ks + m2;
            f32x4 gcv, bhv;
#pragma unroll
            for (int e = 0; e < 4; ++e) {
                float gm = ld[mb][e]; gm *= dpp_shr1(gm, 1); gm *= dpp_shr1(gm, 2); gm *= dpp_shr1(gm, 4); gm *= dpp_shr1(gm, 8);
                const float gc = __shfl(gm, lane | 15), gp = dpp_shr1(gm, 1), gi = __builtin_amdgcn_rcpf(gm), ec = gc * gi;
                const float kn = kk[mb][e] * kinv, bb = kn * ai[mb][e];
                at2[m2][e] = -kn * gp; bt2[m2][e] = bb * gi; kt2[m2][e] = k2[mb][e] * gi; rt[mb][e] = zr[mb][e] * gm;
                bhv[e] = bb * ec; kh[mb][e] = k2[mb][e] * ec; gcv[e] = gc; }
            if (fr == 0) *(f32x4*)(P.GC + (size_t)unit * 64 + 16 * mb + 4 * fq) = gcv;
#pragma unroll
            for (int reg = 0; reg < 4; ++reg) { const int o = (16 * mb + 4 * fq + reg) * 32 + fr * 2;
                *(LAS bf16*)(wl + IMG_A + o) = (bf16)pk2z(at2[m2][reg]); *(LAS bf16*)(wl + IMG_B + o) = (bf16)pk2z(bhv[reg]); }
        }
        pa[ks] = pk8v(at2[0], at2[1]); pb[ks] = pk8v(bt2[0], bt2[1]); pk[ks] = pk8v(kt2[0], kt2[1]); pr[ks] = pk8v(rt[2 * ks], rt[2 * ks + 1]);
    }
    const f32x4 z4b = {0.f, 0.f, 0.f, 0.f};
    f32x4 Aab = mfma16(pb[1], pa[1], mfma16(pb[0], pa[0], z4b));
    f32x4 AakT = mfma16(pa[1], pk[1], mfma16(pa[0], pk[0], z4b));
    f32x4 Arb = mfma16(pb[1], pr[1], mfma16(pb[0], pr[0], z4b));
    f32x4 Ark = mfma16(pk[1], pr[1], mfma16(pk[0], pr[0], z4b));
#pragma unroll
    for (int e = 0; e < 4; ++e) { const int rr = 4 * fq + e; Aab[e] = rr < fr ? Aab[e] : 0.f; AakT[e] = fr < rr ? AakT[e] : 0.f; Arb[e] = rr <= fr ? Arb[e] : 0.f; Ark[e] = rr <= fr ? Ark[e] : 0.f; }
    LAS float* As = (LAS float*)(wl + 5 * B1_IMG);
#pragma unroll
    for (int e = 0; e < 4; ++e) As[(4 * fq + e) * 16 + fr] = Aab[e];
    LDS_WAIT();
    float x[16];
#pragma unroll
    for (int s = 15; s >= 0; --s) { float acc = (s == fr) ? 1.f : 0.f;
        const f32x4 r0 = *(const LAS f32x4*)(As + s * 16), r1 = *(const LAS f32x4*)(As + s * 16 + 4), r2 = *(const LAS f32x4*)(As + s * 16 + 8), r3 = *(const LAS f32x4*)(As + s * 16 + 12);
        const float rowv[16] = {r0[0], r0[1], r0[2], r0[3], r1[0], r1[1], r1[2], r1[3], r2[0], r2[1], r2[2], r2[3], r3[0], r3[1], r3[2], r3[3]};
#pragma unroll
        for (int uu = s + 1; uu < 16; ++uu) acc += rowv[uu] * x[uu];
        x[s] = acc; if ((s & 1) == 0) asm volatile("" ::: "memory"); }
    f32x4 xs;
#pragma unroll
    for (int e = 0; e < 4; ++e) xs[e] = fq == 0 ? x[e] : fq == 1 ? x[4 + e] : fq == 2 ? x[8 + e] : x[12 + e];
    const bf16x8 Tsel = pk4z(xs);
    f32x4 W1[4];
#pragma unroll
    for (int mb = 0; mb < 4; ++mb) W1[mb] = mfma16(lds4z(wl + IMG_A + (16 * mb + fr) * 32 + 8 * fq), Tsel, z4);
    const f32x4 GT = mfma16(Tsel, pk4z(AakT), z4);
    img_write(wl + IMG_W, W1, fr, fq);
    f32x4 M1T[4];
    const bf16x8 GTp = pk4z(GT);
#pragma unroll
    for (int mb = 0; mb < 4; ++mb) M1T[mb] = mfma16(lds4z(wl + IMG_B + (16 * mb + fr) * 32 + 8 * fq), GTp, kh[mb]);
    img_write(wl + IMG_M, M1T, fr, fq);
    LDS_WAIT();
    const bf16x8 Arbp = pk4z(Arb);
    f32x4 RE[4];
#pragma unroll
    for (int mb = 0; mb < 4; ++mb) RE[mb] = mfma16(lds4z(wl + IMG_W + (16 * mb + fr) * 32 + 8 * fq), Arbp, rt[mb]);
    const f32x4 M2 = mfma16(GTp, Arbp, Ark);
    {   bf16* w1s = P.W1S + (size_t)unit * 1024 + fr * 32; bf16* re = P.REFF + (size_t)unit * 1024 + fr * 32;
#pragma unroll
        for (int kp = 0; kp < 2; ++kp) { const int sg = kp * 512 + fq * 8;
            v4u w; w.x = pk2(W1[2 * kp][0], W1[2 * kp][1]); w.y = pk2(W1[2 * kp][2], W1[2 * kp][3]); w.z = pk2(W1[2 * kp + 1][0], W1[2 * kp + 1][1]); w.w = pk2(W1[2 * kp + 1][2], W1[2 * kp + 1][3]); *(v4u*)(w1s + sg) = w;
            w.x = pk2(RE[2 * kp][0], RE[2 * kp][1]); w.y = pk2(RE[2 * kp][2], RE[2 * kp][3]); w.z = pk2(RE[2 * kp + 1][0], RE[2 * kp + 1][1]); w.w = pk2(RE[2 * kp + 1][2], RE[2 * kp + 1][3]); *(v4u*)(re + sg) = w; }
        const v2u m2p = {pk2(M2[0], M2[1]), pk2(M2[2], M2[3])};
#pragma unroll
        for (int mb = 0; mb < 4; ++mb) {
            const v2u bq = *(const LAS v2u*)(wl + IMG_B + (16 * mb + fr) * 32 + 8 * fq), mq = *(const LAS v2u*)(wl + IMG_M + (16 * mb + fr) * 32 + 8 * fq);
            *(v4u*)(P.BM + (((size_t)unit * 64 + 16 * mb + fr) * 4 + fq) * 8) = (v4u){bq.x, bq.y, mq.x, mq.y};
            const v2u vq = *(const LAS v2u*)(wl + IMG_V + (16 * mb + fr) * 32 + 8 * fq);
            P.REC[((size_t)unit * 4 + mb) * 64 + lane] = (v4u){vq.x, vq.y, m2p.x, m2p.y}; }
    }
    LDS_WAIT();
}
constexpr int NSEG = 16, SEGCH = NCH / NSEG;
struct ChainIn { bf16x8 w1[2], re[2], bm[4]; v4u rec; f32x4 gc[4]; };
template <int MODE> DI void chain_load(ChainIn& c, const RwkvP& P, int unit, int rb, int lane) {
    const int fr = lane & 15, fq = lane >> 4;
    const bf16* w1s = P.W1S + (size_t)unit * 1024 + fr * 32 + fq * 8;
    c.w1[0] = ld8(w1s); c.w1[1] = ld8(w1s + 512);
    if (MODE == 2) { const bf16* re = P.REFF + (size_t)unit * 1024 + fr * 32 + fq * 8; c.re[0] = ld8(re); c.re[1] = ld8(re + 512); }
#pragma unroll
    for (int mb = 0; mb < 4; ++mb) { c.bm[mb] = ld8(P.BM + (((size_t)unit * 64 + 16 * mb + fr) * 4 + fq) * 8); c.gc[mb] = *(const f32x4*)(P.GC + (size_t)unit * 64 + 16 * mb + 4 * fq); }
    if (MODE != 1) c.rec = P.REC[((size_t)unit * 4 + rb) * 64 + lane];
}
template <int MODE> DI void chain_step(f32x4 (&S)[4], const ChainIn& c, float* ypre  ) {
    const f32x4 z4 = {0.f, 0.f, 0.f, 0.f};
    const bf16x8 b0 = pk8v(S[0], S[1]), b1 = pk8v(S[2], S[3]);
    f32x4 ut = mfma16(c.w1[1], b1, mfma16(c.w1[0], b0, z4));
    if (MODE == 2) {
        v4u vlo; vlo.x = c.rec.x; vlo.y = c.rec.y; vlo.z = 0u; vlo.w = 0u;
        v4u m2a; m2a.x = c.rec.z; m2a.y = c.rec.w; m2a.z = 0u; m2a.w = 0u;
        f32x4 y = mfma16(__builtin_bit_cast(bf16x8, m2a), __builtin_bit_cast(bf16x8, vlo), z4);
        y = mfma16(c.re[0], b0, y); y = mfma16(c.re[1], b1, y);
#pragma unroll
        for (int e = 0; e < 4; ++e) ypre[(size_t)e * 512] = y[e];
    }
    v4u uv; uv.x = pk2(ut[0], ut[1]); uv.y = pk2(ut[2], ut[3]); uv.z = MODE == 1 ? 0u : c.rec.x; uv.w = MODE == 1 ? 0u : c.rec.y;
    const bf16x8 ub = __builtin_bit_cast(bf16x8, uv);
#pragma unroll
    for (int mb = 0; mb < 4; ++mb) S[mb] = mfma16(c.bm[mb], ub, S[mb] * c.gc[mb]);
}
template <int MODE> DI void chain_run(f32x4 (&S)[4], const RwkvP& P, int unit0, int nsteps  , int rb, float* yp, int lane) {
    ChainIn c0, c1, c2;
    chain_load<MODE>(c0, P, unit0, rb, lane); chain_load<MODE>(c1, P, unit0 + 1, rb, lane);
    int c = 0;
    for (; c + 3 <= nsteps; c += 3) {
        chain_load<MODE>(c2, P, unit0 + c + 2, rb, lane);
        chain_step<MODE>(S, c0, yp + (size_t)c * 16 * 512);
        if (c + 3 < nsteps) chain_load<MODE>(c0, P, unit0 + c + 3, rb, lane);
        chain_step<MODE>(S, c1, yp + (size_t)(c + 1) * 16 * 512);
        if (c + 4 < nsteps) chain_load<MODE>(c1, P, unit0 + c + 4, rb, lane);
        chain_step<MODE>(S, c2, yp + (size_t)(c + 2) * 16 * 512);
    }
    if (c < nsteps) { chain_step<MODE>(S, c0, yp + (size_t)c * 16 * 512); ++c; }
    if (c < nsteps) { chain_step<MODE>(S, c1, yp + (size_t)c * 16 * 512); ++c; }
}
DI void chain_step_dual(f32x4 (&SQ)[4], f32x4 (&SP)[4], const ChainIn& c) {
    const f32x4 z4 = {0.f, 0.f, 0.f, 0.f};
    const bf16x8 q0 = pk8v(SQ[0], SQ[1]), q1 = pk8v(SQ[2], SQ[3]), p0 = pk8v(SP[0], SP[1]), p1 = pk8v(SP[2], SP[3]);
    const f32x4 utq = mfma16(c.w1[1], q1, mfma16(c.w1[0], q0, z4)), utp = mfma16(c.w1[1], p1, mfma16(c.w1[0], p0, z4));
    v4u uq; uq.x = pk2(utq[0], utq[1]); uq.y = pk2(utq[2], utq[3]); uq.z = c.rec.x; uq.w = c.rec.y;
    v4u up; up.x = pk2(utp[0], utp[1]); up.y = pk2(utp[2], utp[3]); up.z = 0u; up.w = 0u;
    const bf16x8 ubq = __builtin_bit_cast(bf16x8, uq), ubp = __builtin_bit_cast(bf16x8, up);
#pragma unroll
    for (int mb = 0; mb < 4; ++mb) { SQ[mb] = mfma16(c.bm[mb], ubq, SQ[mb] * c.gc[mb]); SP[mb] = mfma16(c.bm[mb], ubp, SP[mb] * c.gc[mb]); }
}
DI void chain_pass1(const RwkvP& P, float* QSEG, float* PSEGT, int seq, int g, int rb, int lane) {
    const int fr = lane & 15, fq = lane >> 4;
    f32x4 SQ[4], SP[4];
#pragma unroll
    for (int mb = 0; mb < 4; ++mb)
#pragma unroll
        for (int e = 0; e < 4; ++e) { SQ[mb][e] = 0.f; SP[mb][e] = ((16 * mb + 4 * fq + e) == (16 * rb + fr)) ? 1.f : 0.f; }
    const int unit0 = seq * NCH + g * SEGCH;
    {   ChainIn c0, c1, c2;
        chain_load<0>(c0, P, unit0, rb, lane); chain_load<0>(c1, P, unit0 + 1, rb, lane);
        int c = 0;
        for (; c + 3 <= SEGCH; c += 3) {
            chain_load<0>(c2, P, unit0 + c + 2, rb, lane);
            chain_step_dual(SQ, SP, c0);
            if (c + 3 < SEGCH) chain_load<0>(c0, P, unit0 + c + 3, rb, lane);
            chain_step_dual(SQ, SP, c1);
            if (c + 4 < SEGCH) chain_load<0>(c1, P, unit0 + c + 4, rb, lane);
            chain_step_dual(SQ, SP, c2);
        }
        if (c < SEGCH) { chain_step_dual(SQ, SP, c0); ++c; }
        if (c < SEGCH) { chain_step_dual(SQ, SP, c1); ++c; }
    }
    const size_t sb = ((size_t)seq * NSEG + g) * 4096;
#pragma unroll
    for (int mb = 0; mb < 4; ++mb) *(f32x4*)(QSEG + sb + (size_t)(16 * rb + fr) * 64 + 16 * mb + 4 * fq) = SQ[mb];
#pragma unroll
    for (int mb = 0; mb < 4; ++mb)
#pragma unroll
        for (int e = 0; e < 4; ++e) PSEGT[sb + (size_t)((mb * 2 + (rb >> 1)) * 2 + (rb & 1)) * 256 + ((4 * fq + e) + 16 * (fr >> 2)) * 4 + (fr & 3)] = SP[mb][e];
}
DI void split_hl(const f32x4 a, const f32x4 b, bf16x8& hi, bf16x8& lo) {
    f32x4 ah, bh;
#pragma unroll
    for (int e = 0; e < 4; ++e) { ah[e] = rbf(a[e]); bh[e] = rbf(b[e]); }
    hi = pk8v(ah, bh); lo = pk8v(a - ah, b - bh);
}
DI void chain_pass23(const RwkvP& P, const float* QSEG, const float* PSEGT, int seq, int g, int rb, float* wkv_out, int lane) {
    const int fr = lane & 15, fq = lane >> 4, b = seq >> 3, h = seq & 7;
    f32x4 S[4]; for (int mb = 0; mb < 4; ++mb) S[mb] = (f32x4){0.f, 0.f, 0.f, 0.f};
    f32x4 pc[4][2][2], pn[4][2][2];
#define P2_LOAD(PD_, GP_) do { const size_t sb_ = ((size_t)seq * NSEG + (GP_)) * 4096; _Pragma("unroll") for (int mb = 0; mb < 4; ++mb) { \
        _Pragma("unroll") for (int ks = 0; ks < 2; ++ks) { const float* pr_ = PSEGT + sb_ + (size_t)((mb * 2 + ks) * 2) * 256 + (fr + 16 * fq) * 4; PD_[mb][ks][0] = *(const f32x4*)pr_; PD_[mb][ks][1] = *(const f32x4*)(pr_ + 256); } } } while (0)
    if (g > 0) P2_LOAD(pc, 0);
    for (int gp = 0; gp < g; ++gp) {
        f32x4 qc[4];
        { const size_t sb_ = ((size_t)seq * NSEG + gp) * 4096;
#pragma unroll
          for (int mb = 0; mb < 4; ++mb) qc[mb] = *(const f32x4*)(QSEG + sb_ + (size_t)(16 * rb + fr) * 64 + 16 * mb + 4 * fq); }
        if (gp + 1 < g) P2_LOAD(pn, gp + 1);
        bf16x8 bh[2], bl[2]; split_hl(S[0], S[1], bh[0], bl[0]); split_hl(S[2], S[3], bh[1], bl[1]);
#pragma unroll
        for (int mb = 0; mb < 4; ++mb) { f32x4 acc = {0.f, 0.f, 0.f, 0.f};
#pragma unroll
            for (int ks = 0; ks < 2; ++ks) { bf16x8 ah, al; split_hl(pc[mb][ks][0], pc[mb][ks][1], ah, al);
                acc = mfma16(ah, bh[ks], acc); acc = mfma16(al, bh[ks], acc); acc = mfma16(ah, bl[ks], acc); }
            S[mb] = acc + qc[mb]; }
#pragma unroll
        for (int mb = 0; mb < 4; ++mb) {
#pragma unroll
            for (int ks = 0; ks < 2; ++ks) { pc[mb][ks][0] = pn[mb][ks][0]; pc[mb][ks][1] = pn[mb][ks][1]; } }
    }
#undef P2_LOAD
    float* yp = P.YPRE + ((size_t)b * TSEQ + (size_t)g * SEGCH * 16 + 4 * fq) * 512 + h * 64 + 16 * rb + fr;
    chain_run<2>(S, P, seq * NCH + g * SEGCH, SEGCH, rb, yp, lane);
    if (g == NSEG - 1) {
#pragma unroll
        for (int mb = 0; mb < 4; ++mb) *(f32x4*)(wkv_out + (size_t)(16 * rb + fr) * 64 + 16 * mb + 4 * fq) = S[mb];
    }
}
constexpr int GC_GUP = 0, GC_F = 64 * 272, GC_BYTES = 64 * 272 + 256 * 4;
DI void gate_cache_fill(const RwkvP& P, int h, LAS unsigned char* gc, int tid) {
#pragma unroll
    for (int q = 0; q < 2; ++q) { const int idx = tid + 512 * q, row = idx >> 4, ch = idx & 15;
        *(LAS v4u*)(gc + GC_GUP + row * 272 + ch * 16) = *(const v4u*)(P.gupT + (size_t)(h * 64 + row) * 128 + ch * 8); }
    LAS float* f = (LAS float*)(gc + GC_F);
    if (tid < 64) { f[tid] = P.gng[h * 64 + tid]; f[64 + tid] = P.gnb[h * 64 + tid]; }
    if (tid >= 64 && tid < 192) f[128 + tid - 64] = P.mu[1664 + tid - 64];
}
constexpr int B3_GP = 272, B3_YP = 272, B3_VP = 144, B3_G = 0, B3_Y = 17 * B3_GP, B3_V = B3_Y + 16 * B3_YP, B3_WLDS = B3_V + 16 * B3_VP;
DI void rwkv_b3_unit(const RwkvP& P, int unit, const LAS unsigned char* gc, LAS unsigned char* wl, int lane) {
    asm volatile("" : "+v"(lane));
    const int fr = lane & 15, fq = lane >> 4;
    const int seq = unit >> 9, c = unit & 511, b = seq >> 3, h = seq & 7;
    const size_t row0 = (size_t)b * TSEQ + 16 * c;
    const f32x4 z4 = {0.f, 0.f, 0.f, 0.f};
    const LAS float* gf = (const LAS float*)(gc + GC_F);
    const bf16* row0p = P.PR + row0 * PRP;
    v4u tg[5], ty[4], tv[2];
#pragma unroll
    for (int i = 0; i < 5; ++i) { const int idx = lane + 64 * i; if (idx < 272) { const int rr = idx >> 4, pc = idx & 15; const bf16* rp = (rr == 0 && c == 0) ? P.ZROW : row0p + (rr - 1) * PRP; tg[i] = *(const v4u*)(rp + 1664 + pc * 8); } }
#pragma unroll
    for (int i = 0; i < 4; ++i) { const int idx = lane + 64 * i, rr = idx >> 4, pc = idx & 15; ty[i] = *(const v4u*)(P.YPRE + (row0 + rr) * 512 + h * 64 + pc * 4); }
#pragma unroll
    for (int i = 0; i < 2; ++i) { const int idx = lane + 64 * i, rr = idx >> 3, pc = idx & 7; tv[i] = *(const v4u*)(P.VV + (row0 + rr) * 512 + h * 64 + pc * 8); }
    const float bon = P.BON[(row0 + fr) * 8 + h];
#pragma unroll
    for (int i = 0; i < 5; ++i) { const int idx = lane + 64 * i; if (idx < 272) { const int rr = idx >> 4, pc = idx & 15; *(LAS v4u*)(wl + B3_G + rr * B3_GP + pc * 16) = tg[i]; } }
#pragma unroll
    for (int i = 0; i < 4; ++i) { const int idx = lane + 64 * i, rr = idx >> 4, pc = idx & 15; *(LAS v4u*)(wl + B3_Y + rr * B3_YP + pc * 16) = ty[i]; }
#pragma unroll
    for (int i = 0; i < 2; ++i) { const int idx = lane + 64 * i, rr = idx >> 3, pc = idx & 7; *(LAS v4u*)(wl + B3_V + rr * B3_VP + pc * 16) = tv[i]; }
    LDS_WAIT();
    const LAS unsigned char* gcr = wl + B3_G + (fr + 1) * B3_GP; const LAS unsigned char* gpr = wl + B3_G + fr * B3_GP;
    bf16x8 sg[4];
#pragma unroll
    for (int ks = 0; ks < 4; ++ks) { float z[8]; lerp8l(gcr, gpr, (8 * fq + 32 * ks) * 2, gf + 128 + 8 * fq + 32 * ks, z);
        sg[ks] = pk8(fsigmoid(z[0]), fsigmoid(z[1]), fsigmoid(z[2]), fsigmoid(z[3]), fsigmoid(z[4]), fsigmoid(z[5]), fsigmoid(z[6]), fsigmoid(z[7])); }
    f32x4 g[4], y[4]; float s = 0.f;
#pragma unroll
    for (int mb = 0; mb < 4; ++mb) { f32x4 a = z4;
#pragma unroll
        for (int ks = 0; ks < 4; ++ks) a = mfma16(*(const LAS bf16x8*)(gc + GC_GUP + (16 * mb + fr) * 272 + 16 * fq + 64 * ks), sg[ks], a);
        g[mb] = a;
        y[mb] = *(const LAS f32x4*)(wl + B3_Y + fr * B3_YP + (16 * mb + 4 * fq) * 4); s += (y[mb][0] + y[mb][1]) + (y[mb][2] + y[mb][3]); }
    s += __shfl_xor(s, 16); s += __shfl_xor(s, 32);
    const float mean = s * (1.f / 64.f); float q = 0.f;
#pragma unroll
    for (int mb = 0; mb < 4; ++mb) { y[mb] = y[mb] - mean; q += (y[mb][0] * y[mb][0] + y[mb][1] * y[mb][1]) + (y[mb][2] * y[mb][2] + y[mb][3] * y[mb][3]); }
    q += __shfl_xor(q, 16); q += __shfl_xor(q, 32);
    const float rstd = 1.0f / sqrtf(q * (1.f / 64.f) + GN_EPS);
    LDS_WAIT();
#pragma unroll
    for (int mb = 0; mb < 4; ++mb) { const int cl = 16 * mb + 4 * fq;
        const f32x4 gg = *(const LAS f32x4*)(gf + cl), gb = *(const LAS f32x4*)(gf + 64 + cl); const v2u vw = *(const LAS v2u*)(wl + B3_V + fr * B3_VP + cl * 2);
        const f32x4 v = {bflo(vw.x), bfhi(vw.x), bflo(vw.y), bfhi(vw.y)};
        const f32x4 o = (y[mb] * rstd * gg + gb + v * bon) * g[mb];
        v2u w; w.x = pk2(o[0], o[1]); w.y = pk2(o[2], o[3]); *(LAS v2u*)(wl + B3_G + fr * B3_VP + cl * 2) = w; }
    LDS_WAIT();
#pragma unroll
    for (int i = 0; i < 2; ++i) { const int idx = lane + 64 * i, rr = idx >> 3, pc = idx & 7; *(v4u*)(P.MIX + (row0 + rr) * 1024 + 512 + h * 64 + pc * 8) = *(const LAS v4u*)(wl + B3_G + rr * B3_VP + pc * 16); }
    LDS_WAIT();
}
DI f32x16 dec_gemm(const bf16* A, const bf16* Wt, int K, LAS float* red  , int wave, int lane) {
    const int r = lane & 31, h = lane >> 5, kw = K >> 3;
    const bf16* ap = A + (size_t)r * K + wave * kw + 8 * h; const bf16* bp = Wt + (size_t)r * K + wave * kw + 8 * h;
    f32x16 acc; for (int i = 0; i < 16; ++i) acc[i] = 0.f;
#pragma unroll 16
    for (int k = 0; k < kw; k += 16) acc = mfma32(ld8(ap + k), ld8(bp + k), acc);
    __syncthreads();
#pragma unroll
    for (int i = 0; i < 16; ++i) red[(wave * 16 + i) * 64 + lane] = acc[i];
    __syncthreads();
    if (wave == 0) {
#pragma unroll
        for (int i = 0; i < 16; ++i) { float s = 0.f;
#pragma unroll
            for (int w = 0; w < 8; ++w) s += red[(w * 16 + i) * 64 + lane];
            asm volatile("" : "+v"(s) :: "memory"); acc[i] = s; } }
    return acc;
}
DI void dec_row_stats(const float* st, LAS float* sc, int lane) {
    if (lane < 32) { float s = 0.f, q = 0.f; const f32x4* p = (const f32x4*)(st + (size_t)lane * 64);
#pragma unroll
        for (int i = 0; i < 16; ++i) { const f32x4 v = p[i]; s += v[0] + v[2]; q += v[1] + v[3]; if ((i & 3) == 3) asm volatile("" : "+v"(s), "+v"(q) :: "memory"); }
        const float mu = s * (1.f / 1024.f), var = fmaxf(q * (1.f / 1024.f) - mu * mu, 0.f); sc[2 * lane] = mu; sc[2 * lane + 1] = 1.0f / sqrtf(var + LN_EPS); }
    LDS_WAIT();
}
struct DecP {
    unsigned char* dec; int l;
    const float* xs;
    const float *c1in, *c2in, *c1up, *c2up, *g1, *b1, *g2p, *b2p;
    const bf16 *win, *winu, *wout, *wup, *wdn;
    float* out;
};
DI void dec_unit_in(const DecP& D, int u, LAS float* red, LAS float* sc, int wave, int lane) {
    const int r32 = lane & 31, hi = lane >> 5;
    if (u < 105) {
        const int n = 32 * u + r32; const bool fold = D.l > 0;
        const f32x16 acc = dec_gemm((const bf16*)(D.dec + DEC_XB2), D.win + (size_t)(32 * u) * DM, DM, red, wave, lane);
        if (wave != 0) return;
        if (fold) dec_row_stats((const float*)(D.dec + DEC_ST2), sc, lane);
        const float c1 = fold ? D.c1in[n] : 0.f, c2 = fold ? D.c2in[n] : 0.f; const int on = n < 1024 ? lgcl2orig(n) : n;
        float* PD = (float*)(D.dec + DEC_PD);
#pragma unroll
        for (int i = 0; i < 16; ++i) { const int row = crow(i, hi); float mu = 0.f, rs = 1.f; if (fold) { mu = sc[2 * row]; rs = sc[2 * row + 1]; } PD[(size_t)row * NIN + on] = (acc[i] - mu * c1) * rs + c2; }
    } else {
        const int v = u - 105, n = 32 * v + r32;
        const f32x16 acc = dec_gemm((const bf16*)(D.dec + DEC_SHB) + (size_t)D.l * MD * DM, D.winu + (size_t)(32 * v) * DM, DM, red, wave, lane);
        if (wave != 0) return;
        float* PS = (float*)(D.dec + DEC_PS);
#pragma unroll
        for (int i = 0; i < 16; ++i) PS[(size_t)crow(i, hi) * NRWU + n] = acc[i];
    }
    LDS_WAIT();
}
DI void dec_unit_res(const bf16* A, const bf16* Wt, int K, int u, bool raw, const float* src, const float* sstat, const float* g, const float* b, float* T, bf16* XB, float* ostat, float* shiftout, LAS float* red, LAS float* sc, int wave, int lane) {
    const int r32 = lane & 31, hi = lane >> 5, n = 32 * u + r32;
    const f32x16 acc = dec_gemm(A, Wt + (size_t)(32 * u) * K, K, red, wave, lane);
    if (wave != 0) return;
    if (!raw) dec_row_stats(sstat, sc, lane);
    const float gg = raw ? 1.f : g[n], bb = raw ? 0.f : b[n];
#pragma unroll
    for (int i = 0; i < 16; ++i) { const int row = crow(i, hi); float mu = 0.f, rs = 1.f; if (!raw) { mu = sc[2 * row]; rs = sc[2 * row + 1]; }
        const float x = (src[(size_t)row * DM + n] - mu) * rs * gg + bb; const float t = ALPHA * x + acc[i];
        T[(size_t)row * DM + n] = t; XB[(size_t)row * DM + n] = (bf16)f2bf(t); if (shiftout) shiftout[(size_t)row * DM + n] = x;
        float s = t, q = t * t;
#pragma unroll
        for (int o = 1; o < 32; o <<= 1) { s += __shfl_xor(s, o); q += __shfl_xor(q, o); }
        if (r32 == 0) { ostat[((size_t)row * 32 + u) * 2] = s; ostat[((size_t)row * 32 + u) * 2 + 1] = q; } }
    LDS_WAIT();
}
DI void dec_unit_up(const DecP& D, int u, LAS float* red, LAS float* sc, int wave, int lane) {
    const int r32 = lane & 31, hi = lane >> 5, n = 32 * u + r32;
    const f32x16 acc = dec_gemm((const bf16*)(D.dec + DEC_XB1), D.wup + (size_t)(32 * u) * DM, DM, red, wave, lane);
    if (wave != 0) return;
    dec_row_stats((const float*)(D.dec + DEC_ST1), sc, lane);
    const float c1 = D.c1up[n], c2 = D.c2up[n]; bf16* HB = (bf16*)(D.dec + DEC_HB);
#pragma unroll
    for (int i = 0; i < 16; ++i) { const int row = crow(i, hi); const float v = fmaxf((acc[i] - sc[2 * row] * c1) * sc[2 * row + 1] + c2, 0.f); HB[(size_t)row * FFD + n] = (bf16)f2bf(v * v); }
    LDS_WAIT();
}
DI void dec_attn_task(const DecP& D, const float* ck, const float* cv, const float* rope, int bd, int h, int p, int lane) {
    const int g = lane >> 4, dq = lane & 15, dd = 1 << (2 * p);
    const float* PD = (const float*)(D.dec + DEC_PD) + (size_t)bd * NIN;
    const f32x4 rr0 = *(const f32x4*)(rope + ((size_t)8192 * 32 + ((4 * dq) & 31)) * 2), rr1 = *(const f32x4*)(rope + ((size_t)8192 * 32 + ((4 * dq) & 31)) * 2 + 4);
    const f32x4 cs = {rr0[0], rr0[2], rr1[0], rr1[2]}, sn = {rr0[1], rr0[3], rr1[1], rr1[3]};
    const float sgn = dq < 8 ? -1.f : 1.f;
    f32x4 q = *(const f32x4*)(PD + h * 64 + 4 * dq), kn = *(const f32x4*)(PD + 512 + h * 64 + 4 * dq); const f32x4 vn = *(const f32x4*)(PD + 1024 + h * 64 + 4 * dq);
    { f32x4 qp, kp;
#pragma unroll
      for (int e = 0; e < 4; ++e) { qp[e] = __shfl_xor(q[e], 8); kp[e] = __shfl_xor(kn[e], 8); }
      q = q * cs + qp * sn * sgn; kn = kn * cs + kp * sn * sgn; }
    if (p == 0 && g == 0) { *(f32x4*)(D.out + O_KS + ((size_t)D.l * MD + bd) * 512 + h * 64 + 4 * dq) = kn; *(f32x4*)(D.out + O_VS + ((size_t)D.l * MD + bd) * 512 + h * 64 + 4 * dq) = vn; }
    float s0 = (q[0] * kn[0] + q[1] * kn[1]) + (q[2] * kn[2] + q[3] * kn[3]);
#pragma unroll
    for (int o = 1; o < 16; o <<= 1) s0 += __shfl_xor(s0, o);
    s0 *= 0.125f;
    const size_t cbase = (((size_t)D.l * MD + bd) * 2048) * 512 + h * 64 + 4 * dq;
    float mx = -INFINITY, den = 0.f; f32x4 o4 = {0.f, 0.f, 0.f, 0.f};
#pragma unroll 8
    for (int it = 0; it < 32; ++it) { const int j = 1 + 4 * it + g; const size_t off = cbase + (size_t)(2048 - j * dd) * 512;
        const f32x4 kr = *(const f32x4*)(ck + off); const f32x4 vr = *(const f32x4*)(cv + off);
        float s = (q[0] * kr[0] + q[1] * kr[1]) + (q[2] * kr[2] + q[3] * kr[3]);
#pragma unroll
        for (int o = 1; o < 16; o <<= 1) s += __shfl_xor(s, o);
        s *= 0.125f;
        const float mn = fmaxf(mx, s), sc = fexp(mx - mn), pj = fexp(s - mn);
        den = den * sc + pj; o4 = o4 * sc + vr * pj; mx = mn; }
    float mg = fmaxf(mx, __shfl_xor(mx, 16)); mg = fmaxf(mg, __shfl_xor(mg, 32)); mg = fmaxf(mg, s0);
    { const float sc = fexp(mx - mg); den *= sc; o4 = o4 * sc; }
    den += __shfl_xor(den, 16); den += __shfl_xor(den, 32);
#pragma unroll
    for (int e = 0; e < 4; ++e) { o4[e] += __shfl_xor(o4[e], 16); o4[e] += __shfl_xor(o4[e], 32); }
    const float p0 = fexp(s0 - mg); den += p0; o4 = (o4 + vn * p0) * (1.0f / den); mx = mg;
    if (g == 0) *(f32x4*)((float*)(D.dec + DEC_OP) + ((size_t)p * MD + bd) * 512 + h * 64 + 4 * dq) = o4;
    if (lane == 0) ((float*)(D.dec + DEC_LSE))[((size_t)p * MD + bd) * 8 + h] = mx + __logf(den);
}
DI void dec_rwkv_task(const DecP& D, const float* const* in, int bd, int h, LAS float* sv  , int lane) {
    const int l = D.l, ch = h * 64 + lane;
    const float* PD = (const float*)(D.dec + DEC_PD) + (size_t)bd * NIN + RW0; const float* PS = (const float*)(D.dec + DEC_PS) + (size_t)bd * NRWU;
    const float* mu = in[8] + (size_t)l * 1792;
    auto zf = [&](int col) { const float pr = PD[col], pv = PS[col]; return pr + (pv - pr) * mu[col]; };
    const float zr = zf(ch), zk = zf(512 + ch), zv0 = zf(1024 + ch);
    float vl = 0.f; if (l > 0 && lane < 32) { const float pr = PD[1792 + lane], pv = PS[1792 + lane]; vl = pr + (pv - pr) * in[9][(size_t)(l - 1) * 32 + lane]; }
    sv[lane] = ftanh(zf(1536 + lane)); sv[64 + lane] = zf(1600 + lane); sv[128 + lane] = fsigmoid(zf(1664 + lane)); sv[192 + lane] = fsigmoid(zf(1728 + lane)); sv[256 + lane] = vl;
    LDS_WAIT();
    float dw = 0.f, da = 0.f, dv = 0.f, gt = 0.f;
    const float* du = in[11] + (size_t)l * 64 * 512 + ch; const float* iu = in[13] + (size_t)l * 64 * 512 + ch; const float* gu = in[14] + (size_t)l * 128 * 512 + ch;
#pragma unroll 2
    for (int m4 = 0; m4 < 16; ++m4) { const f32x4 a = *(const LAS f32x4*)(sv + 4 * m4), b = *(const LAS f32x4*)(sv + 64 + 4 * m4), c = *(const LAS f32x4*)(sv + 128 + 4 * m4), d = *(const LAS f32x4*)(sv + 192 + 4 * m4);
#pragma unroll
        for (int e = 0; e < 4; ++e) { const int m = 4 * m4 + e; dw += a[e] * du[(size_t)m * 512]; da += b[e] * iu[(size_t)m * 512]; gt += c[e] * gu[(size_t)m * 512] + d[e] * gu[(size_t)(64 + m) * 512]; } }
    if (l > 0) { const float* vu = in[16] + (size_t)(l - 1) * 32 * 512 + ch;
#pragma unroll
        for (int m4 = 0; m4 < 8; ++m4) { const f32x4 a = *(const LAS f32x4*)(sv + 256 + 4 * m4);
#pragma unroll
            for (int e = 0; e < 4; ++e) dv += a[e] * vu[(size_t)(4 * m4 + e) * 512]; } }
    const float w = -fsoftplus(-(in[10][(size_t)l * 512 + ch] + dw)) - 0.5f, decay = fexp(-fexp(w));
    const float a = fsigmoid(in[12][(size_t)l * 512 + ch] + da);
    float* VFD = (float*)(D.dec + DEC_VF) + (size_t)bd * 512 + ch;
    float v = zv0; if (l == 0) *VFD = zv0; else v = zv0 + (*VFD - zv0) * fsigmoid(in[15][(size_t)(l - 1) * 512 + ch] + dv);
    const float kr = zk * in[17][(size_t)l * 512 + ch]; const float kn = kr / fmaxf(sqrtf(wave_sum(kr * kr)), 1e-12f);
    const float k2 = zk * (1.f + (a - 1.f) * in[18][(size_t)l * 512 + ch]);
    const float bon = wave_sum(zr * k2 * in[19][(size_t)l * 512 + ch]);
    LDS_WAIT();
    sv[320 + lane] = -kn; sv[384 + lane] = decay; sv[448 + lane] = kn * a; sv[512 + lane] = k2; sv[576 + lane] = zr; sv[640 + lane] = v;
    LDS_WAIT();
    const float* S0 = in[3] + (((size_t)l * MD + bd) * NH + h) * 4096;
    float* So = D.out + O_WKS + (((size_t)l * MD + bd) * NH + h) * 4096;
    { const int rr = lane >> 4, cq = lane & 15;
      const f32x4 a4 = *(const LAS f32x4*)(sv + 320 + 4 * cq), w4 = *(const LAS f32x4*)(sv + 384 + 4 * cq), b4 = *(const LAS f32x4*)(sv + 448 + 4 * cq), k4 = *(const LAS f32x4*)(sv + 512 + 4 * cq), r4 = *(const LAS f32x4*)(sv + 576 + 4 * cq);
      f32x4 Sr[16];
#pragma unroll
      for (int q = 0; q < 16; ++q) Sr[q] = *(const f32x4*)(S0 + (size_t)(4 * q + rr) * 64 + 4 * cq);
#pragma unroll
      for (int q = 0; q < 16; ++q) { const int i = 4 * q + rr;
          float sa = (Sr[q][0] * a4[0] + Sr[q][1] * a4[1]) + (Sr[q][2] * a4[2] + Sr[q][3] * a4[3]);
#pragma unroll
          for (int o = 1; o < 16; o <<= 1) sa += __shfl_xor(sa, o);
          const float vi = sv[640 + i];
          const f32x4 s4 = Sr[q] * w4 + b4 * sa + k4 * vi; *(f32x4*)(So + (size_t)i * 64 + 4 * cq) = s4;
          float yp = (s4[0] * r4[0] + s4[1] * r4[1]) + (s4[2] * r4[2] + s4[3] * r4[3]);
#pragma unroll
          for (int o = 1; o < 16; o <<= 1) yp += __shfl_xor(yp, o);
          if (cq == 0) sv[704 + i] = yp; } }
    LDS_WAIT();
    const float y = sv[704 + lane];
    const float mean = wave_sum(y) * (1.f / 64.f), dy = y - mean, var = wave_sum(dy * dy) * (1.f / 64.f);
    const float o = (dy * (1.0f / sqrtf(var + GN_EPS)) * in[20][(size_t)l * 512 + ch] + in[21][(size_t)l * 512 + ch] + bon * v) * gt;
    ((float*)(D.dec + DEC_MIX))[(size_t)bd * DM + 512 + ch] = o;
    LDS_WAIT();
}
DI void dec_finalize_row(const DecP& D, const float* gain, int bd, int lane) {
    const int h = lane >> 3; const float* L = (const float*)(D.dec + DEC_LSE); const float* OPD = (const float*)(D.dec + DEC_OP);
    const float l0 = L[((size_t)0 * MD + bd) * 8 + h], l1 = L[((size_t)1 * MD + bd) * 8 + h], l2 = L[((size_t)2 * MD + bd) * 8 + h];
    const float mx = fmaxf(l0, fmaxf(l1, l2)); float w0 = fexp(l0 - mx), w1 = fexp(l1 - mx), w2 = fexp(l2 - mx); const float inv = 1.0f / (w0 + w1 + w2); w0 *= inv; w1 *= inv; w2 *= inv;
    float v[8]; float ss = 0.f;
#pragma unroll
    for (int e = 0; e < 8; ++e) { v[e] = w0 * OPD[((size_t)0 * MD + bd) * 512 + lane * 8 + e] + w1 * OPD[((size_t)1 * MD + bd) * 512 + lane * 8 + e] + w2 * OPD[((size_t)2 * MD + bd) * 512 + lane * 8 + e]; ss += v[e] * v[e]; }
    ss = wave_sum(ss); const float rinv = 1.0f / sqrtf(ss * (1.f / 512.f) + RMS_EPS);
    bf16* MB = (bf16*)(D.dec + DEC_MIXB) + (size_t)bd * DM; const float* MX = (const float*)(D.dec + DEC_MIX) + (size_t)bd * DM + 512;
#pragma unroll
    for (int e = 0; e < 8; ++e) { MB[lane * 8 + e] = (bf16)f2bf(v[e] * rinv * gain[lane * 8 + e]); MB[512 + lane * 8 + e] = (bf16)f2bf(MX[lane * 8 + e]); }
}
#ifndef PH_MASK
#define PH_MASK 0x1ff
#endif
#define PH_ON(k) ((PH_MASK >> (k)) & 1)
#ifndef PH_DUP
#define PH_DUP 0
#endif
#define PH_REP(k) for (int rep_ = 0; rep_ < (((PH_DUP >> (k)) & 1) ? 2 : 1); ++rep_)
DI unsigned lds_task_next(volatile LAS unsigned* ctr, int lane) {
    unsigned t = 0; if (lane == 0) t = __hip_atomic_fetch_add((LAS unsigned*)ctr, 1u, __ATOMIC_RELAXED, __HIP_MEMORY_SCOPE_WORKGROUP);
    return (unsigned)__builtin_amdgcn_readfirstlane((int)t);
}
DI DecP make_dec(unsigned char* ws, const float* const* in, float* out, int l) {
    DecP D; D.dec = ws + WS_DEC; D.l = l; D.xs = in[1];
    D.c1in = (const float*)(ws + WS_C1IN) + l * NIN; D.c2in = (const float*)(ws + WS_C2IN) + l * NIN; D.c1up = (const float*)(ws + WS_C1UP) + l * FFD; D.c2up = (const float*)(ws + WS_C2UP) + l * FFD;
    D.g1 = in[24] + (size_t)l * DM; D.b1 = in[25] + (size_t)l * DM; D.g2p = l > 0 ? in[28] + (size_t)(l - 1) * DM : nullptr; D.b2p = l > 0 ? in[29] + (size_t)(l - 1) * DM : nullptr;
    D.win = (const bf16*)(ws + WS_WIN) + (size_t)l * NIN * DM; D.winu = (const bf16*)(ws + WS_WINU) + (size_t)l * NRWU * DM; D.wout = (const bf16*)(ws + WS_WOUT) + (size_t)l * DM * DM;
    D.wup = (const bf16*)(ws + WS_WUP) + (size_t)l * FFD * DM; D.wdn = (const bf16*)(ws + WS_WDN) + (size_t)l * DM * FFD; D.out = out; return D;
}
DI RwkvP make_rwkv(unsigned char* ws, const float* const* in, int l) {
    RwkvP R; R.PR = (const bf16*)(ws + WS_PR); R.mu = in[8] + (size_t)l * 1792; R.muv = l > 0 ? in[9] + (size_t)(l - 1) * 32 : nullptr;
    R.dbase = in[10] + (size_t)l * 512; R.ibase = in[12] + (size_t)l * 512; R.vbase = l > 0 ? in[15] + (size_t)(l - 1) * 512 : nullptr; R.ksk = in[17] + (size_t)l * 512; R.ksa = in[18] + (size_t)l * 512; R.brk = in[19] + (size_t)l * 512;
    R.gng = in[20] + (size_t)l * 512; R.gnb = in[21] + (size_t)l * 512;
    R.dupT = (const bf16*)(ws + WS_DUPT) + (size_t)l * 512 * 64; R.iupT = (const bf16*)(ws + WS_IUPT) + (size_t)l * 512 * 64; R.vupT = l > 0 ? (const bf16*)(ws + WS_VUPT) + (size_t)(l - 1) * 512 * 32 : nullptr; R.gupT = (const bf16*)(ws + WS_GUPT) + (size_t)l * 512 * 128;
    R.ZROW = (const bf16*)(ws + WS_CTL + 512 * 1024); R.VF = (bf16*)(ws + WS_VF); R.VV = (bf16*)(ws + WS_VV); R.BON = (float*)(ws + WS_BON); R.GC = (float*)(ws + WS_GC); R.W1S = (bf16*)(ws + WS_PT); R.REFF = (bf16*)(ws + WS_REFF); R.BM = (bf16*)(ws + WS_QT); R.REC = (v4u*)(ws + WS_YLOC);
    R.YPRE = (float*)(ws + WS_YPRE); R.MIX = (bf16*)(ws + WS_MIX); R.layer0 = (l == 0); return R;
}
#define PHASE_VARS() int tid_p = (int)threadIdx.x; asm volatile("" : "+v"(tid_p)); const int lane = tid_p & 63; const int wave = __builtin_amdgcn_readfirstlane(tid_p >> 6); \
    unsigned zo_p; asm volatile("s_mov_b32 %0, 0" : "=s"(zo_p)); unsigned char* ws = args.ws + zo_p; const float* const* in = args.in + zo_p; float* out = args.out + zo_p; \
    const int gw = F.vcu * NWAVES + wave; const int rgw = (F.G - 1 - (int)blockIdx.x) * NWAVES + wave; LAS float* dsc = (LAS float*)(L3 + 65536); LAS float* dred = (LAS float*)L3; const int rwg = F.G - 1 - (int)blockIdx.x; (void)gw; (void)rgw; (void)dsc; (void)dred; (void)rwg; (void)lane; (void)in; (void)out
__global__ void __launch_bounds__(NWAVES * 64, 2) mega_fwd(Args args) {
    extern __shared__ __attribute__((aligned(16))) unsigned char lds[];
    Frame F;
    F.lds = lds; F.MISC = (volatile LAS unsigned*)((LAS unsigned char*)lds + MISC_OFF);
    F.tid = threadIdx.x; F.lane = F.tid & 63; F.wave = __builtin_amdgcn_readfirstlane(F.tid >> 6);
    F.G = gridDim.x; { const int bx = blockIdx.x; F.vcu = (F.G % 8 == 0) ? (bx % 8) * (F.G / 8) + bx / 8 : bx; }
    F.gw = F.vcu * NWAVES + F.wave; F.NGW = F.G * NWAVES;
    F.in = args.in; F.out = args.out; F.ws = args.ws; F.ctl = (gu32*)(args.ws + WS_CTL);
    LAS unsigned char* L3 = (LAS unsigned char*)lds;
    for (int u = F.tid; u < (LDS_BYTES - RING_BYTES) / 4; u += NWAVES * 64) ((LAS unsigned*)(L3 + RING_BYTES))[u] = 0u;
    __syncthreads();
    XcdBarrier bar = xcd_barrier_post((unsigned*)(F.ctl + CW_BAR), F.MISC + 8);
#define GRID_BAR() do { XcdBarrier b2_ = bar; asm volatile("" : "+s"(b2_.x)); xcd_barrier(b2_); } while (0)

    PH_REP(0) { if (PH_ON(0)) p0_prologue(F);
    GRID_BAR(); }

    for (int l = 0; l < DEPTH; ++l) {
        PH_REP(1) {
        if (PH_ON(1))
        {   PHASE_VARS(); const DecP D = make_dec(ws, in, out, l);
            pg8::Gemm g{(const pg8::bf16_t*)(ws + WS_XB2), (const pg8::bf16_t*)D.win, M, NIN, DM}; pg8::StaticOrder S; S.init(M, NIN, F.G, (int)blockIdx.x);
            pg8::EpiIn E{ws, out, l};
            pg8::gemm_phase<pg8::EpiIn, pg8::StaticOrder, true, true>((PG8_LAS unsigned char*)L3, g, S, E, tid_p);
            for (int u = rwg; u < 162; u += F.G) dec_unit_in(D, u, dred, dsc, wave, lane);
        }
        GRID_BAR();
        }

#define ATT_QUEUE() do { LAS unsigned char* wl_ = L3 + wave * 10240; const int bh_ = F.vcu >> 4, span_ = F.vcu & 15; \
        for (;;) { const unsigned t_ = lds_task_next(F.MISC, lane); if (t_ >= 48u) break; \
            if (t_ >= 48u) { const int dt_ = (int)blockIdx.x * 4 + (int)(t_ - 48u); \
                if (dt_ < 768) dec_attn_task(D, in[4], in[5], (const float*)(ws + WS_ROPE), dt_ / 24, (dt_ % 24) / 3, dt_ % 3, lane); \
                else dec_rwkv_task(D, in, (dt_ - 768) >> 3, (dt_ - 768) & 7, (LAS float*)wl_, lane); continue; } \
            const int p_ = (int)t_ >> 4, idx_ = (int)t_ & 15; \
            const int cls_ = p_ == 0 ? 0 : p_ == 1 ? (idx_ >> 2) : idx_, qblk_ = p_ == 0 ? span_ * 16 + idx_ : p_ == 1 ? span_ * 4 + (idx_ & 3) : span_; \
            attn_task((const bf16*)(ws + WS_QB), (const bf16*)(ws + WS_KB), (const bf16*)(ws + WS_VB), (bf16*)(ws + WS_OP), (float*)(ws + WS_LSE), bh_ >> 3, bh_ & 7, p_, cls_, qblk_, wl_, lane); } } while (0)
        PH_REP(3) {
        if (PH_ON(3))
        {   PHASE_VARS(); const DecP D = make_dec(ws, in, out, l); const RwkvP R = make_rwkv(ws, in, l);
            if (tid_p == 0) F.MISC[0] = 0u;
            if (l == 0) colsum_finish(ws, gw * 64 + lane, F.NGW * 64);
            { LAS unsigned char* wl1 = L3 + wave * 12288; LAS unsigned char* hc = L3 + 8 * 12288;
              head_cache_fill(R, (F.vcu >> 4) & 7, hc, tid_p);
              __syncthreads();
#pragma unroll 1
              for (int i = 0; i < 4; ++i) rwkv_b1_unit(R, F.vcu * 32 + wave + 8 * i, wl1, hc, lane); }
            VM_WAIT(); __syncthreads();
            if (wave >= 4) { const int dt = (int)blockIdx.x * 4 + (wave - 4);
                if (dt < 768) dec_attn_task(D, in[4], in[5], (const float*)(ws + WS_ROPE), dt / 24, (dt % 24) / 3, dt % 3, lane);
                else dec_rwkv_task(D, in, (dt - 768) >> 3, (dt - 768) & 7, (LAS float*)(L3 + wave * 10240), lane); }
            if (wave < 4) chain_pass1(R, (float*)(ws + WS_SEGQ), (float*)(ws + WS_SEGP), F.vcu >> 4, F.vcu & 15, wave, lane);
            ATT_QUEUE();
            if ((PH_DUP >> 12) & 1) { __syncthreads(); if (tid_p == 0) F.MISC[0] = 0u; __syncthreads(); ATT_QUEUE(); }
        }
        GRID_BAR();
        }
        PH_REP(9) {
        if (PH_ON(3))
        {   PHASE_VARS(); const DecP D = make_dec(ws, in, out, l); const RwkvP R = make_rwkv(ws, in, l);
            const int seq = F.vcu >> 4, sg = F.vcu & 15;
            LAS unsigned char* gcache = L3 + 98304; gate_cache_fill(R, seq & 7, gcache, tid_p);
            if (wave < 4) chain_pass23(R, (const float*)(ws + WS_SEGQ), (const float*)(ws + WS_SEGP), seq, sg, wave, out + O_WKP + ((size_t)l * 16 + seq) * 4096, lane);
            else { for (int i = 0; i < 16; ++i) attn_finalize_row((const bf16*)(ws + WS_OP), (const float*)(ws + WS_LSE), in[22] + (size_t)l * 512, (bf16*)(ws + WS_MIX), (int)blockIdx.x * 64 + (wave - 4) * 16 + i, lane);
                if (blockIdx.x < MD && wave == 4) dec_finalize_row(D, in[22] + (size_t)l * 512, (int)blockIdx.x, lane); }
            VM_WAIT(); __syncthreads();
#pragma unroll 1
            for (int i = 0; i < 4; ++i) rwkv_b3_unit(R, seq * NCH + sg * SEGCH + wave + 8 * i, gcache, L3 + wave * 12288, lane);
        }
        GRID_BAR();
        }

        PH_REP(5) {
        if (PH_ON(5))
        {   PHASE_VARS(); const DecP D = make_dec(ws, in, out, l);
            pg8::Gemm g{(const pg8::bf16_t*)(ws + WS_MIX), (const pg8::bf16_t*)D.wout, M, DM, DM}; pg8::StaticOrder S; S.init(M, DM, F.G, (int)blockIdx.x);
            pg8::EpiRes<false> E{ws, in, out, l};
            pg8::gemm_phase<pg8::EpiRes<false>, pg8::StaticOrder, false, true>((PG8_LAS unsigned char*)L3, g, S, E, tid_p);
            for (int u = rwg; u < 32; u += F.G)
                dec_unit_res((const bf16*)(D.dec + DEC_MIXB), D.wout, DM, u, l == 0, l == 0 ? D.xs : (const float*)(D.dec + DEC_T2), (const float*)(D.dec + DEC_ST2), D.g2p, D.b2p, (float*)(D.dec + DEC_T1), (bf16*)(D.dec + DEC_XB1), (float*)(D.dec + DEC_ST1),
                             out + O_SHS + (size_t)l * MD * DM, dred, dsc, wave, lane);
        }
        GRID_BAR();
        }

        PH_REP(6) {
        if (PH_ON(6))
        {   PHASE_VARS(); const DecP D = make_dec(ws, in, out, l);
            pg8::Gemm g{(const pg8::bf16_t*)(ws + WS_XB1), (const pg8::bf16_t*)D.wup, M, FFD, DM}; pg8::StaticOrder S; S.init(M, FFD, F.G, (int)blockIdx.x);
            pg8::EpiUp E{ws, l};
            pg8::gemm_phase<pg8::EpiUp, pg8::StaticOrder, true, true>((PG8_LAS unsigned char*)L3, g, S, E, tid_p);
            for (int u = rwg; u < 128; u += F.G) dec_unit_up(D, u, dred, dsc, wave, lane);
        }
        GRID_BAR();
        }

        PH_REP(7) {
        if (PH_ON(7))
        {   PHASE_VARS(); const DecP D = make_dec(ws, in, out, l);
            pg8::Gemm g{(const pg8::bf16_t*)(ws + WS_H), (const pg8::bf16_t*)D.wdn, M, DM, FFD}; pg8::StaticOrder S; S.init(M, DM, F.G, (int)blockIdx.x);
            pg8::EpiRes<true> E{ws, in, out, l};
            PH_REP(11) { pg8::gemm_phase<pg8::EpiRes<true>, pg8::StaticOrder, false, true>((PG8_LAS unsigned char*)L3, g, S, E, tid_p); }
            PH_REP(10) for (int u = rwg; u < 32; u += F.G)
                dec_unit_res((const bf16*)(D.dec + DEC_HB), D.wdn, FFD, u, false, (const float*)(D.dec + DEC_T1), (const float*)(D.dec + DEC_ST1), D.g1, D.b1, (float*)(D.dec + DEC_T2), (bf16*)(D.dec + DEC_XB2), (float*)(D.dec + DEC_ST2), nullptr, dred, dsc, wave, lane);
        }
        GRID_BAR();
        }
    }
    if (PH_ON(8))
    {   PHASE_VARS(); const float* g = in[28] + (size_t)3 * DM; const float* b = in[29] + (size_t)3 * DM;
        for (int r = gw; r < M; r += F.NGW) { float mu, rs; pg8::row_stats((const float*)(ws + WS_STAT2), r, mu, rs);
            const v2u* t = (const v2u*)((const bf16*)(ws + WS_XB2) + (size_t)r * DM) + lane; f32x4* o = (f32x4*)(out + O_Y + (size_t)r * DM) + lane;
#pragma unroll
            for (int j = 0; j < 4; ++j) { const f32x4 gg = *((const f32x4*)g + lane + 64 * j), bb = *((const f32x4*)b + lane + 64 * j); const v2u w = t[64 * j]; const f32x4 tv = {bflo(w.x), bfhi(w.x), bflo(w.y), bfhi(w.y)}; o[64 * j] = (tv - mu) * rs * gg + bb; } }
        if (rgw < MD) { LAS float* fsc = dsc + wave * 64; dec_row_stats((const float*)(ws + WS_DEC + DEC_ST2), fsc, lane); const float mu = fsc[2 * rgw], rs = fsc[2 * rgw + 1];
            const f32x4* t = (const f32x4*)((const float*)(ws + WS_DEC + DEC_T2) + (size_t)rgw * DM) + lane; f32x4* o = (f32x4*)(out + O_YS + (size_t)rgw * DM) + lane;
#pragma unroll
            for (int j = 0; j < 4; ++j) { const f32x4 gg = *((const f32x4*)g + lane + 64 * j), bb = *((const f32x4*)b + lane + 64 * j); o[64 * j] = (t[64 * j] - mu) * rs * gg + bb; } }
    }
}

extern "C" void kernel_launch(void* const* d_in, const int* in_sizes, int n_in, void* d_out, int out_size, void* d_ws, size_t ws_size, hipStream_t stream) {
    static int grid = 0;
    if (grid == 0) {
        if (n_in != 30 || out_size != (int)O_END || ws_size < WS_END) { fprintf(stderr, "kernel_launch: unexpected problem (n_in %d, out %d, ws %zu); nothing launched\n", n_in, out_size, ws_size); grid = -1; return; }
        int dev = 0, cus = 0, per_cu = 0;
        if (hipGetDevice(&dev) != hipSuccess || hipDeviceGetAttribute(&cus, hipDeviceAttributeMultiprocessorCount, dev) != hipSuccess) { fprintf(stderr, "kernel_launch: device query failed\n"); grid = -1; return; }
        if (hipFuncSetAttribute((const void*)mega_fwd, hipFuncAttributeMaxDynamicSharedMemorySize, LDS_BYTES) != hipSuccess) { fprintf(stderr, "kernel_launch: hipFuncSetAttribute failed\n"); grid = -1; return; }
        if (hipOccupancyMaxActiveBlocksPerMultiprocessor(&per_cu, (const void*)mega_fwd, NWAVES * 64, LDS_BYTES) != hipSuccess || per_cu < 1) fprintf(stderr, "kernel_launch: occupancy query reports %d\n", per_cu);
        (void)hipGetLastError();
        if (cus < 256) { fprintf(stderr, "kernel_launch: needs 256 CUs (found %d)\n", cus); grid = -1; return; }
        grid = 256;
    }
    if (grid < 0) return;
    if (hipMemsetAsync((char*)d_ws + WS_CTL, 0, CTL_ZERO_BYTES, stream) != hipSuccess) { fprintf(stderr, "kernel_launch: memset failed\n"); return; }
    Args a{};
    for (int i = 0; i < 30; ++i) a.in[i] = (const float*)d_in[i];
    a.out = (float*)d_out; a.ws = (unsigned char*)d_ws;
    hipLaunchKernelGGL(mega_fwd, dim3(grid), dim3(NWAVES * 64), LDS_BYTES, stream, a);
    const hipError_t le = hipPeekAtLastError();
    if (le != hipSuccess) fprintf(stderr, "kernel_launch: launch failed: %s\n", hipGetErrorName(le));
}
```

Before: 3.148 ms.

## Stage epilogue row stats, fold vectors and chain decay gates in LDS

Before each persistent GEMM phase (in-projection and FFN-up), each workgroup precomputes LayerNorm row mean/rstd and the folded c1/c2 column vectors for up to four of its tiles into an LDS table. The epilogue then looks these up instead of doing per-lane global loads and row-stat reductions. The RWKV chain passes now read the per-chunk decay gates from an LDS copy instead of carrying them through the global prefetch registers, and chain_run is unrolled by four. The LDS budget grows, which may reduce occupancy or collide with other LDS regions. The table only holds four tiles per workgroup, so a workgroup given more than four units would fall back to slot 0 and read the wrong values.

```diff
diff --git a/kernel.hip b/kernel.hip
--- a/kernel.hip
+++ b/kernel.hip
@@ -42,30 +42,47 @@
 }
 typedef float f32x2e __attribute__((ext_vector_type(2)));
 typedef unsigned u32x2e __attribute__((ext_vector_type(2)));
+constexpr int ETAB_OFF = 132096, ETAB_SLOT = 4096;
+constexpr int ETAB_IDS = ETAB_OFF + 4 * ETAB_SLOT;
+template <class Sched> __device__ __forceinline__ void etab_fill(PG8_LAS unsigned char* lds0, const Sched& S, const float* stat, const float* c1, const float* c2, bool fold, int tid) {
+#pragma unroll 1
+    for (int i = 0; i < 4; ++i) { Unit u; const bool ok = S.next(i, u);
+        if (tid == 0) { ((PG8_LAS int*)(lds0 + ETAB_IDS))[2 * i] = ok ? u.pm : -1; ((PG8_LAS int*)(lds0 + ETAB_IDS))[2 * i + 1] = ok ? u.pn : -1; }
+        if (!ok) continue;
+        PG8_LAS unsigned char* slot = lds0 + ETAB_OFF + i * ETAB_SLOT;
+        if (tid < 256) { float mu = 0.f, rs = 1.f; if (fold) row_stats(stat, u.pm * BM + tid, mu, rs); ((PG8_LAS f32x2e*)slot)[tid] = (f32x2e){mu, rs}; }
+        else { const int c = u.pn * BM + tid - 256; ((PG8_LAS float*)(slot + 2048))[tid - 256] = fold ? c1[c] : 0.f; ((PG8_LAS float*)(slot + 3072))[tid - 256] = fold ? c2[c] : 0.f; }
+    }
+}
+__device__ __forceinline__ const PG8_LAS unsigned char* etab_find(const PG8_LAS unsigned char* lds0, const Unit& u) {
+    const PG8_LAS int* ids = (const PG8_LAS int*)(lds0 + ETAB_IDS); int s = 0;
+#pragma unroll
+    for (int i = 1; i < 4; ++i) if (ids[2 * i] == u.pm && ids[2 * i + 1] == u.pn) s = i;
+    return lds0 + ETAB_OFF + s * ETAB_SLOT;
+}
 struct EpiIn {
     static constexpr bool PERM = true, AFTER_DRAIN = false;
-    unsigned char* ws; float* out; int l;
+    unsigned char* ws; float* out; int l; const PG8_LAS unsigned char* lds0;
     __device__ __forceinline__ void operator()(const f32x4 (&acc)[2][2][4][2], const Unit& u, int wr, int wc, int fr, int fq) const {
         asm volatile("" ::: "memory"); __builtin_amdgcn_sched_barrier(0);
-        const int fold = l > 0; const float* stat = (const float*)(ws + WSO_STAT2); const float* c1 = (const float*)(ws + WSO_C1IN) + l * 3584; const float* c2 = (const float*)(ws + WSO_C2IN) + l * 3584;
+        const PG8_LAS unsigned char* slot = etab_find(lds0, u);
+        const PG8_LAS f32x2e* st = (const PG8_LAS f32x2e*)slot; const PG8_LAS float* tc1 = (const PG8_LAS float*)(slot + 2048); const PG8_LAS float* tc2 = (const PG8_LAS float*)(slot + 3072);
         bf16_t* QB = (bf16_t*)(ws + WSO_QB); bf16_t* KB = (bf16_t*)(ws + WSO_KB); bf16_t* VB = (bf16_t*)(ws + WSO_VB); bf16_t* PR = (bf16_t*)(ws + WSO_PR); const float* rope = (const float*)(ws + WSO_ROPE);
         float* outk = out + OO_KP + (size_t)l * 2 * 2048 * 512; float* outv = out + OO_VP + (size_t)l * 2 * 2048 * 512; const float qscale = 0.125f * 1.4426950408889634f;
         const int cb = u.pn * BM + wc * 32 + 8 * fq;
         const int i0 = 16 * (wc & 1) + 4 * fq; const bool roped = u.pn < 4;
         const int rbase = u.pm * BM + wr * 64 + fr;
-        float mu8[8], rs8[8];
-#pragma unroll
-        for (int gq = 0; gq < 8; ++gq) { mu8[gq] = 0.f; rs8[gq] = 1.f; if (fold) row_stats(stat, rbase + (gq >> 2) * HALF + (gq & 3) * 16, mu8[gq], rs8[gq]); }
+        const int cl = wc * 32 + 8 * fq;
 #pragma unroll
         for (int bj = 0; bj < 2; ++bj) {
             f32x4 c1v[2], c2v[2];
 #pragma unroll
-            for (int n = 0; n < 2; ++n) { c1v[n] = fold ? *(const f32x4*)(c1 + cb + bj * HALF + n * 4) : (f32x4){0.f, 0.f, 0.f, 0.f}; c2v[n] = fold ? *(const f32x4*)(c2 + cb + bj * HALF + n * 4) : (f32x4){0.f, 0.f, 0.f, 0.f}; }
+            for (int n = 0; n < 2; ++n) { c1v[n] = *(const PG8_LAS f32x4*)(tc1 + cl + bj * HALF + n * 4); c2v[n] = *(const PG8_LAS f32x4*)(tc2 + cl + bj * HALF + n * 4); }
 #pragma unroll
             for (int gq = 0; gq < 8; ++gq) {
                 const int ai = gq >> 2, m = gq & 3;
                 const int r = rbase + ai * HALF + m * 16;
-                const float mu = mu8[gq], rs = rs8[gq];
+                const f32x2e ms = st[ai * HALF + wr * 64 + m * 16 + fr]; const float mu = ms.x, rs = ms.y;
                 f32x4 ra = {0.f, 0.f, 0.f, 0.f}, rb = ra;
                 if (roped) { const float* rp = rope + ((size_t)(r & 8191) * 32 + i0) * 2; ra = *(const f32x4*)rp; rb = *(const f32x4*)(rp + 4); }
                 if ((gq & 3) == 3) asm volatile("" ::: "memory");
@@ -154,25 +171,24 @@
 };
 struct EpiUp {
     static constexpr bool PERM = true, AFTER_DRAIN = false;
-    unsigned char* ws; int l;
+    unsigned char* ws; const PG8_LAS unsigned char* lds0;
     __device__ __forceinline__ void operator()(const f32x4 (&acc)[2][2][4][2], const Unit& u, int wr, int wc, int fr, int fq) const {
         asm volatile("" ::: "memory"); __builtin_amdgcn_sched_barrier(0);
-        const float* stat = (const float*)(ws + WSO_STAT1); const float* c1 = (const float*)(ws + WSO_C1UP) + l * 4096; const float* c2 = (const float*)(ws + WSO_C2UP) + l * 4096; bf16_t* H = (bf16_t*)(ws + WSO_H);
-        const int cb = u.pn * BM + wc * 32 + 8 * fq;
-        float mu8[8], rs8[8];
-#pragma unroll
-        for (int gq = 0; gq < 8; ++gq) row_stats(stat, u.pm * BM + (gq >> 2) * HALF + wr * 64 + (gq & 3) * 16 + fr, mu8[gq], rs8[gq]);
+        bf16_t* H = (bf16_t*)(ws + WSO_H);
+        const PG8_LAS unsigned char* slot = etab_find(lds0, u);
+        const PG8_LAS f32x2e* st = (const PG8_LAS f32x2e*)slot; const PG8_LAS float* tc1 = (const PG8_LAS float*)(slot + 2048); const PG8_LAS float* tc2 = (const PG8_LAS float*)(slot + 3072);
+        const int cb = u.pn * BM + wc * 32 + 8 * fq, cl = wc * 32 + 8 * fq;
 #pragma unroll
         for (int bj = 0; bj < 2; ++bj) {
             f32x4 c1v[2], c2v[2];
 #pragma unroll
-            for (int n = 0; n < 2; ++n) { c1v[n] = *(const f32x4*)(c1 + cb + bj * HALF + 4 * n); c2v[n] = *(const f32x4*)(c2 + cb + bj * HALF + 4 * n); }
+            for (int n = 0; n < 2; ++n) { c1v[n] = *(const PG8_LAS f32x4*)(tc1 + cl + bj * HALF + 4 * n); c2v[n] = *(const PG8_LAS f32x4*)(tc2 + cl + bj * HALF + 4 * n); }
 #pragma unroll
             for (int ai = 0; ai < 2; ++ai) {
 #pragma unroll
                 for (int m = 0; m < 4; ++m) {
-                    const int r = u.pm * BM + ai * HALF + wr * 64 + m * 16 + fr;
-                    const float mu = mu8[ai * 4 + m], rs = rs8[ai * 4 + m];
+                    const int rl = ai * HALF + wr * 64 + m * 16 + fr, r = u.pm * BM + rl;
+                    const f32x2e ms = st[rl]; const float mu = ms.x, rs = ms.y;
                     f32x4 v0 = (acc[ai][bj][m][0] - mu * c1v[0]) * rs + c2v[0], v1 = (acc[ai][bj][m][1] - mu * c1v[1]) * rs + c2v[1];
 #pragma unroll
                     for (int e = 0; e < 4; ++e) { const float a = fmaxf(v0[e], 0.f), b = fmaxf(v1[e], 0.f); v0[e] = a * a; v1[e] = b * b; }
@@ -376,7 +392,7 @@
 constexpr int CW_BAR = 4096;
 constexpr int RING_BYTES = 131072;
 constexpr int MISC_OFF = RING_BYTES + 320;
-constexpr int LDS_BYTES = 147456;
+constexpr int LDS_BYTES = 163840;
 static_assert(pg8::WSO_C1IN == WS_C1IN && pg8::WSO_C2IN == WS_C2IN && pg8::WSO_C1UP == WS_C1UP && pg8::WSO_C2UP == WS_C2UP && pg8::WSO_ROPE == WS_ROPE && pg8::WSO_STAT1 == WS_STAT1 && pg8::WSO_STAT2 == WS_STAT2 &&
               pg8::WSO_XB2 == WS_XB2 && pg8::WSO_XB1 == WS_XB1 && pg8::WSO_T1 == WS_T1 && pg8::WSO_T2 == WS_T2 && pg8::WSO_QB == WS_QB && pg8::WSO_KB == WS_KB && pg8::WSO_VB == WS_VB && pg8::WSO_PR == WS_PR && pg8::WSO_H == WS_H &&
               pg8::OO_SHP == O_SHP && pg8::OO_KP == O_KP && pg8::OO_VP == O_VP, "epilogue offset mirrors");
@@ -763,7 +779,7 @@
         f[HF_DB + tid] = P.dbase[c]; f[HF_IB + tid] = P.ibase[c]; f[HF_VB + tid] = P.layer0 ? 0.f : P.vbase[c]; f[HF_SK + tid] = P.ksk[c]; f[HF_SA + tid] = P.ksa[c]; f[HF_BR + tid] = P.brk[c];
         if (tid < 32) f[HF_MUVR + tid] = P.layer0 ? 0.f : P.muv[tid]; }
 }
-DI void rwkv_b1_unit(const RwkvP& P, int unit, LAS unsigned char* wl, const LAS unsigned char* hc, int lane) {
+DI void rwkv_b1_unit(const RwkvP& P, int unit, LAS unsigned char* wl, const LAS unsigned char* hc, LAS float* gct  , int lane) {
     asm volatile("" : "+v"(lane));
     const int fr = lane & 15, fq = lane >> 4;
     const int seq = unit >> 9, c = unit & 511, b = seq >> 3, h = seq & 7;
@@ -846,7 +862,7 @@
                 const float kn = kk[mb][e] * kinv, bb = kn * ai[mb][e];
                 at2[m2][e] = -kn * gp; bt2[m2][e] = bb * gi; kt2[m2][e] = k2[mb][e] * gi; rt[mb][e] = zr[mb][e] * gm;
                 bhv[e] = bb * ec; kh[mb][e] = k2[mb][e] * ec; gcv[e] = gc; }
-            if (fr == 0) *(f32x4*)(P.GC + (size_t)unit * 64 + 16 * mb + 4 * fq) = gcv;
+            if (fr == 0) { *(f32x4*)(P.GC + (size_t)unit * 64 + 16 * mb + 4 * fq) = gcv; *(LAS f32x4*)(gct + (unit & 31) * 64 + 16 * mb + 4 * fq) = gcv; }
 #pragma unroll
             for (int reg = 0; reg < 4; ++reg) { const int o = (16 * mb + 4 * fq + reg) * 32 + fr * 2;
                 *(LAS bf16*)(wl + IMG_A + o) = (bf16)pk2z(at2[m2][reg]); *(LAS bf16*)(wl + IMG_B + o) = (bf16)pk2z(bhv[reg]); }
@@ -908,18 +924,22 @@
     LDS_WAIT();
 }
 constexpr int NSEG = 16, SEGCH = NCH / NSEG;
-struct ChainIn { bf16x8 w1[2], re[2], bm[4]; v4u rec; f32x4 gc[4]; };
+struct ChainIn { bf16x8 w1[2], re[2], bm[4]; v4u rec; };
+constexpr int GCT_OFF = 149504;
 template <int MODE> DI void chain_load(ChainIn& c, const RwkvP& P, int unit, int rb, int lane) {
     const int fr = lane & 15, fq = lane >> 4;
     const bf16* w1s = P.W1S + (size_t)unit * 1024 + fr * 32 + fq * 8;
     c.w1[0] = ld8(w1s); c.w1[1] = ld8(w1s + 512);
     if (MODE == 2) { const bf16* re = P.REFF + (size_t)unit * 1024 + fr * 32 + fq * 8; c.re[0] = ld8(re); c.re[1] = ld8(re + 512); }
 #pragma unroll
-    for (int mb = 0; mb < 4; ++mb) { c.bm[mb] = ld8(P.BM + (((size_t)unit * 64 + 16 * mb + fr) * 4 + fq) * 8); c.gc[mb] = *(const f32x4*)(P.GC + (size_t)unit * 64 + 16 * mb + 4 * fq); }
+    for (int mb = 0; mb < 4; ++mb) c.bm[mb] = ld8(P.BM + (((size_t)unit * 64 + 16 * mb + fr) * 4 + fq) * 8);
     if (MODE != 1) c.rec = P.REC[((size_t)unit * 4 + rb) * 64 + lane];
 }
-template <int MODE> DI void chain_step(f32x4 (&S)[4], const ChainIn& c, float* ypre  ) {
+template <int MODE> DI void chain_step(f32x4 (&S)[4], const ChainIn& c, float* ypre  , const LAS float* gcl  ) {
     const f32x4 z4 = {0.f, 0.f, 0.f, 0.f};
+    f32x4 gc[4];
+#pragma unroll
+    for (int mb = 0; mb < 4; ++mb) gc[mb] = *(const LAS f32x4*)(gcl + 16 * mb);
     const bf16x8 b0 = pk8v(S[0], S[1]), b1 = pk8v(S[2], S[3]);
     f32x4 ut = mfma16(c.w1[1], b1, mfma16(c.w1[0], b0, z4));
     if (MODE == 2) {
@@ -933,54 +953,56 @@
     v4u uv; uv.x = pk2(ut[0], ut[1]); uv.y = pk2(ut[2], ut[3]); uv.z = MODE == 1 ? 0u : c.rec.x; uv.w = MODE == 1 ? 0u : c.rec.y;
     const bf16x8 ub = __builtin_bit_cast(bf16x8, uv);
 #pragma unroll
-    for (int mb = 0; mb < 4; ++mb) S[mb] = mfma16(c.bm[mb], ub, S[mb] * c.gc[mb]);
-}
-template <int MODE> DI void chain_run(f32x4 (&S)[4], const RwkvP& P, int unit0, int nsteps  , int rb, float* yp, int lane) {
-    ChainIn c0, c1, c2;
-    chain_load<MODE>(c0, P, unit0, rb, lane); chain_load<MODE>(c1, P, unit0 + 1, rb, lane);
-    int c = 0;
-    for (; c + 3 <= nsteps; c += 3) {
-        chain_load<MODE>(c2, P, unit0 + c + 2, rb, lane);
-        chain_step<MODE>(S, c0, yp + (size_t)c * 16 * 512);
-        if (c + 3 < nsteps) chain_load<MODE>(c0, P, unit0 + c + 3, rb, lane);
-        chain_step<MODE>(S, c1, yp + (size_t)(c + 1) * 16 * 512);
-        if (c + 4 < nsteps) chain_load<MODE>(c1, P, unit0 + c + 4, rb, lane);
-        chain_step<MODE>(S, c2, yp + (size_t)(c + 2) * 16 * 512);
-    }
-    if (c < nsteps) { chain_step<MODE>(S, c0, yp + (size_t)c * 16 * 512); ++c; }
-    if (c < nsteps) { chain_step<MODE>(S, c1, yp + (size_t)c * 16 * 512); ++c; }
-}
-DI void chain_step_dual(f32x4 (&SQ)[4], f32x4 (&SP)[4], const ChainIn& c) {
+    for (int mb = 0; mb < 4; ++mb) S[mb] = mfma16(c.bm[mb], ub, S[mb] * gc[mb]);
+}
+template <int MODE> DI void chain_run(f32x4 (&S)[4], const RwkvP& P, int unit0, int nsteps  , int rb, float* yp, const LAS float* gct  , int lane) {
+    ChainIn c0, c1, c2, c3;
+    chain_load<MODE>(c0, P, unit0, rb, lane); chain_load<MODE>(c1, P, unit0 + 1, rb, lane); chain_load<MODE>(c2, P, unit0 + 2, rb, lane);
+    for (int c = 0; c < nsteps; c += 4) {
+        chain_load<MODE>(c3, P, unit0 + c + 3, rb, lane);
+        chain_step<MODE>(S, c0, yp + (size_t)c * 16 * 512, gct + c * 64);
+        if (c + 4 < nsteps) chain_load<MODE>(c0, P, unit0 + c + 4, rb, lane);
+        chain_step<MODE>(S, c1, yp + (size_t)(c + 1) * 16 * 512, gct + (c + 1) * 64);
+        if (c + 5 < nsteps) chain_load<MODE>(c1, P, unit0 + c + 5, rb, lane);
+        chain_step<MODE>(S, c2, yp + (size_t)(c + 2) * 16 * 512, gct + (c + 2) * 64);
+        if (c + 6 < nsteps) chain_load<MODE>(c2, P, unit0 + c + 6, rb, lane);
+        chain_step<MODE>(S, c3, yp + (size_t)(c + 3) * 16 * 512, gct + (c + 3) * 64);
+    }
+}
+DI void chain_step_dual(f32x4 (&SQ)[4], f32x4 (&SP)[4], const ChainIn& c, const LAS float* gcl) {
     const f32x4 z4 = {0.f, 0.f, 0.f, 0.f};
+    f32x4 gc[4];
+#pragma unroll
+    for (int mb = 0; mb < 4; ++mb) gc[mb] = *(const LAS f32x4*)(gcl + 16 * mb);
     const bf16x8 q0 = pk8v(SQ[0], SQ[1]), q1 = pk8v(SQ[2], SQ[3]), p0 = pk8v(SP[0], SP[1]), p1 = pk8v(SP[2], SP[3]);
     const f32x4 utq = mfma16(c.w1[1], q1, mfma16(c.w1[0], q0, z4)), utp = mfma16(c.w1[1], p1, mfma16(c.w1[0], p0, z4));
     v4u uq; uq.x = pk2(utq[0], utq[1]); uq.y = pk2(utq[2], utq[3]); uq.z = c.rec.x; uq.w = c.rec.y;
     v4u up; up.x = pk2(utp[0], utp[1]); up.y = pk2(utp[2], utp[3]); up.z = 0u; up.w = 0u;
     const bf16x8 ubq = __builtin_bit_cast(bf16x8, uq), ubp = __builtin_bit_cast(bf16x8, up);
 #pragma unroll
-    for (int mb = 0; mb < 4; ++mb) { SQ[mb] = mfma16(c.bm[mb], ubq, SQ[mb] * c.gc[mb]); SP[mb] = mfma16(c.bm[mb], ubp, SP[mb] * c.gc[mb]); }
-}
-DI void chain_pass1(const RwkvP& P, float* QSEG, float* PSEGT, int seq, int g, int rb, int lane) {
+    for (int mb = 0; mb < 4; ++mb) { SQ[mb] = mfma16(c.bm[mb], ubq, SQ[mb] * gc[mb]); SP[mb] = mfma16(c.bm[mb], ubp, SP[mb] * gc[mb]); }
+}
+DI void chain_pass1(const RwkvP& P, float* QSEG, float* PSEGT, int seq, int g, int rb, const LAS float* gct0, int lane) {
     const int fr = lane & 15, fq = lane >> 4;
     f32x4 SQ[4], SP[4];
 #pragma unroll
     for (int mb = 0; mb < 4; ++mb)
 #pragma unroll
         for (int e = 0; e < 4; ++e) { SQ[mb][e] = 0.f; SP[mb][e] = ((16 * mb + 4 * fq + e) == (16 * rb + fr)) ? 1.f : 0.f; }
-    const int unit0 = seq * NCH + g * SEGCH;
+    const int unit0 = seq * NCH + g * SEGCH; const LAS float* gct = gct0 + 4 * fq;
     {   ChainIn c0, c1, c2;
         chain_load<0>(c0, P, unit0, rb, lane); chain_load<0>(c1, P, unit0 + 1, rb, lane);
         int c = 0;
         for (; c + 3 <= SEGCH; c += 3) {
             chain_load<0>(c2, P, unit0 + c + 2, rb, lane);
-            chain_step_dual(SQ, SP, c0);
+            chain_step_dual(SQ, SP, c0, gct + c * 64);
             if (c + 3 < SEGCH) chain_load<0>(c0, P, unit0 + c + 3, rb, lane);
-            chain_step_dual(SQ, SP, c1);
+            chain_step_dual(SQ, SP, c1, gct + (c + 1) * 64);
             if (c + 4 < SEGCH) chain_load<0>(c1, P, unit0 + c + 4, rb, lane);
-            chain_step_dual(SQ, SP, c2);
-        }
-        if (c < SEGCH) { chain_step_dual(SQ, SP, c0); ++c; }
-        if (c < SEGCH) { chain_step_dual(SQ, SP, c1); ++c; }
+            chain_step_dual(SQ, SP, c2, gct + (c + 2) * 64);
+        }
+        if (c < SEGCH) { chain_step_dual(SQ, SP, c0, gct + c * 64); ++c; }
+        if (c < SEGCH) { chain_step_dual(SQ, SP, c1, gct + c * 64); ++c; }
     }
     const size_t sb = ((size_t)seq * NSEG + g) * 4096;
 #pragma unroll
@@ -996,7 +1018,7 @@
     for (int e = 0; e < 4; ++e) { ah[e] = rbf(a[e]); bh[e] = rbf(b[e]); }
     hi = pk8v(ah, bh); lo = pk8v(a - ah, b - bh);
 }
-DI void chain_pass23(const RwkvP& P, const float* QSEG, const float* PSEGT, int seq, int g, int rb, float* wkv_out, int lane) {
+DI void chain_pass23(const RwkvP& P, const float* QSEG, const float* PSEGT, int seq, int g, int rb, float* wkv_out, const LAS float* gct0, int lane) {
     const int fr = lane & 15, fq = lane >> 4, b = seq >> 3, h = seq & 7;
     f32x4 S[4]; for (int mb = 0; mb < 4; ++mb) S[mb] = (f32x4){0.f, 0.f, 0.f, 0.f};
     f32x4 pc[4][2][2], pn[4][2][2];
@@ -1023,7 +1045,7 @@
     }
 #undef P2_LOAD
     float* yp = P.YPRE + ((size_t)b * TSEQ + (size_t)g * SEGCH * 16 + 4 * fq) * 512 + h * 64 + 16 * rb + fr;
-    chain_run<2>(S, P, seq * NCH + g * SEGCH, SEGCH, rb, yp, lane);
+    chain_run<2>(S, P, seq * NCH + g * SEGCH, SEGCH, rb, yp, gct0 + 4 * fq, lane);
     if (g == NSEG - 1) {
 #pragma unroll
         for (int mb = 0; mb < 4; ++mb) *(f32x4*)(wkv_out + (size_t)(16 * rb + fr) * 64 + 16 * mb + 4 * fq) = S[mb];
@@ -1326,7 +1348,8 @@
         if (PH_ON(1))
         {   PHASE_VARS(); const DecP D = make_dec(ws, in, out, l);
             pg8::Gemm g{(const pg8::bf16_t*)(ws + WS_XB2), (const pg8::bf16_t*)D.win, M, NIN, DM}; pg8::StaticOrder S; S.init(M, NIN, F.G, (int)blockIdx.x);
-            pg8::EpiIn E{ws, out, l};
+            pg8::etab_fill((PG8_LAS unsigned char*)L3, S, (const float*)(ws + WS_STAT2), D.c1in, D.c2in, l > 0, tid_p); __syncthreads();
+            pg8::EpiIn E{ws, out, l, (const PG8_LAS unsigned char*)L3};
             pg8::gemm_phase<pg8::EpiIn, pg8::StaticOrder, true, true>((PG8_LAS unsigned char*)L3, g, S, E, tid_p);
             for (int u = rwg; u < 162; u += F.G) dec_unit_in(D, u, dred, dsc, wave, lane);
         }
@@ -1350,12 +1373,12 @@
               head_cache_fill(R, (F.vcu >> 4) & 7, hc, tid_p);
               __syncthreads();
 #pragma unroll 1
-              for (int i = 0; i < 4; ++i) rwkv_b1_unit(R, F.vcu * 32 + wave + 8 * i, wl1, hc, lane); }
+              for (int i = 0; i < 4; ++i) rwkv_b1_unit(R, F.vcu * 32 + wave + 8 * i, wl1, hc, (LAS float*)(L3 + GCT_OFF), lane); }
             VM_WAIT(); __syncthreads();
             if (wave >= 4) { const int dt = (int)blockIdx.x * 4 + (wave - 4);
                 if (dt < 768) dec_attn_task(D, in[4], in[5], (const float*)(ws + WS_ROPE), dt / 24, (dt % 24) / 3, dt % 3, lane);
                 else dec_rwkv_task(D, in, (dt - 768) >> 3, (dt - 768) & 7, (LAS float*)(L3 + wave * 10240), lane); }
-            if (wave < 4) chain_pass1(R, (float*)(ws + WS_SEGQ), (float*)(ws + WS_SEGP), F.vcu >> 4, F.vcu & 15, wave, lane);
+            if (wave < 4) chain_pass1(R, (float*)(ws + WS_SEGQ), (float*)(ws + WS_SEGP), F.vcu >> 4, F.vcu & 15, wave, (const LAS float*)(L3 + GCT_OFF), lane);
             ATT_QUEUE();
             if ((PH_DUP >> 12) & 1) { __syncthreads(); if (tid_p == 0) F.MISC[0] = 0u; __syncthreads(); ATT_QUEUE(); }
         }
@@ -1366,7 +1389,9 @@
         {   PHASE_VARS(); const DecP D = make_dec(ws, in, out, l); const RwkvP R = make_rwkv(ws, in, l);
             const int seq = F.vcu >> 4, sg = F.vcu & 15;
             LAS unsigned char* gcache = L3 + 98304; gate_cache_fill(R, seq & 7, gcache, tid_p);
-            if (wave < 4) chain_pass23(R, (const float*)(ws + WS_SEGQ), (const float*)(ws + WS_SEGP), seq, sg, wave, out + O_WKP + ((size_t)l * 16 + seq) * 4096, lane);
+            for (int e = tid_p; e < SEGCH * 64; e += NWAVES * 64) ((LAS float*)(L3 + GCT_OFF))[e] = R.GC[(size_t)(seq * NCH + sg * SEGCH) * 64 + e];
+            __syncthreads();
+            if (wave < 4) chain_pass23(R, (const float*)(ws + WS_SEGQ), (const float*)(ws + WS_SEGP), seq, sg, wave, out + O_WKP + ((size_t)l * 16 + seq) * 4096, (const LAS float*)(L3 + GCT_OFF), lane);
             else { for (int i = 0; i < 16; ++i) attn_finalize_row((const bf16*)(ws + WS_OP), (const float*)(ws + WS_LSE), in[22] + (size_t)l * 512, (bf16*)(ws + WS_MIX), (int)blockIdx.x * 64 + (wave - 4) * 16 + i, lane);
                 if (blockIdx.x < MD && wave == 4) dec_finalize_row(D, in[22] + (size_t)l * 512, (int)blockIdx.x, lane); }
             VM_WAIT(); __syncthreads();
@@ -1393,7 +1418,8 @@
         if (PH_ON(6))
         {   PHASE_VARS(); const DecP D = make_dec(ws, in, out, l);
             pg8::Gemm g{(const pg8::bf16_t*)(ws + WS_XB1), (const pg8::bf16_t*)D.wup, M, FFD, DM}; pg8::StaticOrder S; S.init(M, FFD, F.G, (int)blockIdx.x);
-            pg8::EpiUp E{ws, l};
+            pg8::etab_fill((PG8_LAS unsigned char*)L3, S, (const float*)(ws + WS_STAT1), D.c1up, D.c2up, true, tid_p); __syncthreads();
+            pg8::EpiUp E{ws, (const PG8_LAS unsigned char*)L3};
             pg8::gemm_phase<pg8::EpiUp, pg8::StaticOrder, true, true>((PG8_LAS unsigned char*)L3, g, S, E, tid_p);
             for (int u = rwg; u < 128; u += F.G) dec_unit_up(D, u, dred, dsc, wave, lane);
         }
```

Result: faster. 3.060 ms (-2.8%).
